# Optimization experiments

Hardware: AMD Instinct MI355X
Metric: run time of the kernel (lower is better)

## Reference

```python
"""Hybrid bidirectional encoder layer: parallel multi-scale pooling mixer + dilated sliding-window attention, merged by per-channel sigmoid gates, followed by a SwiGLU FFN and a final RMSNorm.

Inputs:  x_prompt (BATCH, SEQ, D_MODEL), x_sample (DEC_BATCH, DEC_SEQ, D_MODEL), plus per-layer weights stacked on a leading DEPTH axis.
Outputs: (y_prompt (BATCH, SEQ, D_MODEL), y_sample (DEC_BATCH, DEC_SEQ, D_MODEL)).
"""
import math
import jax, jax.numpy as jnp
from jax import lax
import numpy as np

D_MODEL = 1024
BATCH = 32
SEQ = 2048
DEPTH = 1
DEC_BATCH = 16
DEC_SEQ = 2048

HEAD_DIM = 64
HEADS_PER_GROUP = 4
ATTN_PATTERNS = ((128, 1), (512, 4), (2048, 16))
N_ATTN_HEADS = HEADS_PER_GROUP * len(ATTN_PATTERNS)
ATTN_WIDTH = N_ATTN_HEADS * HEAD_DIM
ATTN_OUT_WIDTH = HEADS_PER_GROUP * HEAD_DIM
ROPE_DIM = HEAD_DIM // 4
ROPE_THETA = 500000.0
POOL_WINDOWS = (2, 4, 8, 16)
POOL_WIDTH = D_MODEL // 2
POOL_GROUP = POOL_WIDTH // len(POOL_WINDOWS)
IN_WIDTH = POOL_WIDTH + 3 * ATTN_WIDTH
D_FF = -(-8 * D_MODEL // (3 * 256)) * 256
BLOCK_Q = 64
NORM_EPS = 1e-6


def rmsnorm(x, g):
    xf = x.astype(jnp.float32)
    y = xf * lax.rsqrt(jnp.mean(xf * xf, axis=-1, keepdims=True) + NORM_EPS) * g.astype(jnp.float32)
    return y.astype(x.dtype)


def partial_rope(t, pos):
    half = ROPE_DIM // 2
    inv = jnp.asarray(ROPE_THETA ** (-np.arange(half, dtype=np.float32) / half), dtype=jnp.float32)
    ang = pos[:, None] * inv[None, :]
    cos = jnp.cos(ang)[None, :, None, :]
    sin = jnp.sin(ang)[None, :, None, :]
    tf = t.astype(jnp.float32)
    x1 = tf[..., :half]
    x2 = tf[..., half:ROPE_DIM]
    rot = jnp.concatenate([x1 * cos - x2 * sin, x2 * cos + x1 * sin, tf[..., ROPE_DIM:]], axis=-1)
    return rot.astype(t.dtype)


def pool_mixer(u, maps, scale):
    B, S, _ = u.shape
    uf = u.astype(jnp.float32)
    c = jnp.pad(jnp.cumsum(uf, axis=1), ((0, 0), (1, 0), (0, 0)))
    pos = np.arange(S)
    outs = []
    for g, w in enumerate(POOL_WINDOWS):
        sl = slice(g * POOL_GROUP, (g + 1) * POOL_GROUP)
        lo = np.clip(pos - w // 2, 0, S)
        hi = np.clip(pos + w // 2, 0, S)
        cnt = jnp.asarray((hi - lo).astype(np.float32))[None, :, None]
        cg = c[..., sl]
        outs.append((cg[:, hi] - cg[:, lo]) / cnt - uf[..., sl])
    pooled = jnp.stack(outs, axis=2)
    mixed = jnp.einsum('bsgc,gcd->bsgd', pooled, maps.astype(jnp.float32)).reshape(B, S, POOL_WIDTH)
    return (mixed * scale.astype(jnp.float32)).astype(u.dtype)


def dilated_window_attention(q, k, v, window, dilation):
    B, S, H, E = q.shape
    d = dilation
    n = S // d
    R = (window // 2) // d
    qb = math.gcd(n, BLOCK_Q)
    nb = n // qb
    span = qb + 2 * R

    def to_sub(t):
        return t.reshape(B, n, d, H, E).transpose(0, 2, 1, 3, 4)

    qs = to_sub(q).reshape(B, d, nb, qb, H, E)
    pad = ((0, 0), (0, 0), (R, R), (0, 0), (0, 0))
    kp = jnp.pad(to_sub(k), pad)
    vp = jnp.pad(to_sub(v), pad)
    kidx = np.arange(nb)[:, None] * qb + np.arange(span)[None, :]
    kb = kp[:, :, kidx]
    vb = vp[:, :, kidx]
    s = jnp.einsum('bdnqhe,bdnkhe->bdnhqk', qs, kb, preferred_element_type=jnp.float32) * (E ** -0.5)
    rel = np.arange(span)[None, :] - R - np.arange(qb)[:, None]
    key_sub = kidx - R
    mask = (np.abs(rel) <= R)[None] & ((key_sub >= 0) & (key_sub < n))[:, None, :]
    s = jnp.where(jnp.asarray(mask)[None, None, :, None], s, -jnp.inf)
    m = jnp.max(s, axis=-1, keepdims=True)
    p = jnp.exp(s - m)
    den = jnp.sum(p, axis=-1, keepdims=True)
    o = jnp.einsum('bdnhqk,bdnkhe->bdnqhe', p, vb.astype(jnp.float32)) / den.transpose(0, 1, 2, 4, 3, 5)
    lse = (m + jnp.log(den))[..., 0].transpose(0, 1, 2, 4, 3)
    o = o.reshape(B, d, n, H, E).transpose(0, 2, 1, 3, 4).reshape(B, S, H, E)
    lse = lse.reshape(B, d, n, H).transpose(0, 2, 1, 3).reshape(B, S, H)
    return o, lse


def attention_branch(z_attn):
    B, S, _ = z_attn.shape
    q = z_attn[..., :ATTN_WIDTH].reshape(B, S, N_ATTN_HEADS, HEAD_DIM)
    k = z_attn[..., ATTN_WIDTH:2 * ATTN_WIDTH].reshape(B, S, N_ATTN_HEADS, HEAD_DIM)
    v = z_attn[..., 2 * ATTN_WIDTH:].reshape(B, S, N_ATTN_HEADS, HEAD_DIM)
    pos = jnp.arange(S, dtype=jnp.float32)
    q = partial_rope(q, pos)
    k = partial_rope(k, pos)
    outs, lses = [], []
    for g, (w, dil) in enumerate(ATTN_PATTERNS):
        hs = slice(g * HEADS_PER_GROUP, (g + 1) * HEADS_PER_GROUP)
        o, l = dilated_window_attention(q[:, :, hs], k[:, :, hs], v[:, :, hs], w, dil)
        outs.append(o)
        lses.append(l)
    outs = jnp.stack(outs, axis=0)
    alpha = jax.nn.softmax(jnp.stack(lses, axis=0), axis=0)
    merged = jnp.sum(alpha[..., None] * outs, axis=0).reshape(B, S, ATTN_OUT_WIDTH)
    return merged.astype(z_attn.dtype)


def encoder_forward(x, norm_mix, w_in, pool_maps, pool_scale, w_up_pool, w_up_attn, w_gate, b_gate,
                    w_out, norm_ffn, w_ffn_gate, w_ffn_up, w_ffn_down, norm_final):
    for l in range(DEPTH):
        h = rmsnorm(x, norm_mix[l])
        z = h @ w_in[l]
        a = pool_mixer(z[..., :POOL_WIDTH], pool_maps[l], pool_scale[l]) @ w_up_pool[l]
        b = attention_branch(z[..., POOL_WIDTH:]) @ w_up_attn[l]
        gates = jax.nn.sigmoid(h @ w_gate[l] + b_gate[l])
        g_a = gates[..., :D_MODEL]
        g_b = gates[..., D_MODEL:]
        x = x + (g_a * a + g_b * b) @ w_out[l]
        h = rmsnorm(x, norm_ffn[l])
        x = x + (jax.nn.silu(h @ w_ffn_gate[l]) * (h @ w_ffn_up[l])) @ w_ffn_down[l]
    return rmsnorm(x, norm_final)


def setup_inputs(seed: int = 0) -> dict:
    key = jax.random.key(seed)
    ks = jax.random.split(key, 18)
    f32 = jnp.float32

    def dense(k, shape, fan_in):
        return jax.random.normal(k, shape, f32) * (fan_in ** -0.5)

    def gain(k, shape):
        return 1.0 + 0.05 * jax.random.normal(k, shape, f32)

    return {
        "x_prompt": jax.random.normal(ks[0], (BATCH, SEQ, D_MODEL), f32),
        "x_sample": jax.random.normal(ks[1], (DEC_BATCH, DEC_SEQ, D_MODEL), f32),
        "norm_mix": gain(ks[2], (DEPTH, D_MODEL)),
        "w_in": dense(ks[3], (DEPTH, D_MODEL, IN_WIDTH), D_MODEL),
        "pool_maps": dense(ks[4], (DEPTH, len(POOL_WINDOWS), POOL_GROUP, POOL_GROUP), POOL_GROUP),
        "pool_scale": gain(ks[5], (DEPTH, POOL_WIDTH)),
        "w_up_pool": dense(ks[6], (DEPTH, POOL_WIDTH, D_MODEL), POOL_WIDTH),
        "w_up_attn": dense(ks[7], (DEPTH, ATTN_OUT_WIDTH, D_MODEL), ATTN_OUT_WIDTH),
        "w_gate": dense(ks[8], (DEPTH, D_MODEL, 2 * D_MODEL), D_MODEL),
        "b_gate": 0.02 * jax.random.normal(ks[9], (DEPTH, 2 * D_MODEL), f32),
        "w_out": dense(ks[10], (DEPTH, D_MODEL, D_MODEL), D_MODEL),
        "norm_ffn": gain(ks[11], (DEPTH, D_MODEL)),
        "w_ffn_gate": dense(ks[12], (DEPTH, D_MODEL, D_FF), D_MODEL),
        "w_ffn_up": dense(ks[13], (DEPTH, D_MODEL, D_FF), D_MODEL),
        "w_ffn_down": dense(ks[14], (DEPTH, D_FF, D_MODEL), D_FF),
        "norm_final": gain(ks[15], (D_MODEL,)),
    }


def reference(x_prompt, x_sample, norm_mix, w_in, pool_maps, pool_scale, w_up_pool, w_up_attn, w_gate, b_gate,
              w_out, norm_ffn, w_ffn_gate, w_ffn_up, w_ffn_down, norm_final):
    y_prompt = encoder_forward(x_prompt, norm_mix, w_in, pool_maps, pool_scale, w_up_pool, w_up_attn, w_gate,
                               b_gate, w_out, norm_ffn, w_ffn_gate, w_ffn_up, w_ffn_down, norm_final)
    y_sample = encoder_forward(x_sample, norm_mix, w_in, pool_maps, pool_scale, w_up_pool, w_up_attn, w_gate,
                               b_gate, w_out, norm_ffn, w_ffn_gate, w_ffn_up, w_ffn_down, norm_final)
    return (y_prompt, y_sample)
```

## Files before the change

### kernel.hip

```cpp
#include <hip/hip_runtime.h>
#include <cstdio>
#include <cstdint>
namespace pg8 {
#define PG8_LAS __attribute__((address_space(3)))
typedef unsigned short bf16_t;
typedef short bf16x8 __attribute__((ext_vector_type(8)));
typedef float f32x4 __attribute__((ext_vector_type(4)));
typedef unsigned u32x4 __attribute__((ext_vector_type(4)));
constexpr int BM = 256, BK = 64, HALF = 128, HTB = HALF * BK * 2  , STAGE_BYTES = 8 * HTB, NXCD = 8, WGM = 8;

__host__ __device__ __forceinline__ int lds_byte(int r, int c) { const int st = (r >> 4) * 2 + (c >> 5), rr = r & 15, cc = c & 31, ob = rr * 64 + cc * 2; return st * 1024 + (ob ^ (((ob >> 9) & 1) << 5)); }
__host__ __device__ __forceinline__ void stage_rc(int b, int& R, int& C) { const int st = b / 1024, sb = b % 1024, swz = sb ^ (((sb >> 9) & 1) << 5); R = (st >> 1) * 16 + swz / 64; C = (st & 1) * 32 + (swz % 64) / 2; }
__host__ __device__ __forceinline__ int perm32(int rho) { const int n = rho >> 4, i = rho & 15; return 8 * (i >> 2) + 4 * n + (i & 3); }

struct Unit { int pm, pn; };
struct Gemm { const bf16_t* A; const bf16_t* Bt; int M, N, K; };

struct StaticOrder {
    int nM, nN, nwg, G, c;
    __host__ __device__ void init(int M, int N, int G_, int c_) { nM = M / BM; nN = N / BM; nwg = nM * nN; G = G_; c = c_; }
    __host__ __device__ bool next(int i, Unit& u) const {
        const long L = (long)i * G + c; if (L >= nwg) return false;
        int wgid = (int)L; { const int q = nwg / NXCD, r = nwg % NXCD, xcd = wgid % NXCD, off = wgid / NXCD; wgid = (xcd < r ? xcd * (q + 1) : r * (q + 1) + (xcd - r) * q) + off; }
        const int nig = WGM * nN, gid = wgid / nig, fm = gid * WGM, gsz = (nM - fm) < WGM ? (nM - fm) : WGM;
        u.pm = fm + ((wgid % nig) % gsz); u.pn = (wgid % nig) / gsz; return true;
    }
    __device__ __forceinline__ void a_ready(const Unit&) const {}
    __device__ __forceinline__ void done(const Unit&) const {}
};

__device__ __forceinline__ unsigned cvt_pk_bf16(float lo, float hi) { unsigned r; asm volatile("v_cvt_pk_bf16_f32 %0, %1, %2" : "=v"(r) : "v"(lo), "v"(hi)); return r; }
typedef float f32x2 __attribute__((ext_vector_type(2)));
__device__ __forceinline__ f32x2 gelu_pk(f32x2 v) {
    const f32x2 av = __builtin_elementwise_abs(v), d = av * 0.2316418882f + 1.0f;
    f32x2 t; t.x = __builtin_amdgcn_rcpf(d.x); t.y = __builtin_amdgcn_rcpf(d.y);
    f32x2 q = t * 0.5307027145f + (-0.7265760135f); q = q * t + 0.7107068705f; q = q * t + (-0.142248368f); q = q * t + 0.127414796f; q = q * t;
    const f32x2 s = (v * v) * (-0.72134752044f);
    f32x2 e; e.x = __builtin_amdgcn_exp2f(s.x); e.y = __builtin_amdgcn_exp2f(s.y);
    const f32x2 m = v * (q * e), r = v - m;
    f32x2 o; o.x = v.x < 0.f ? m.x : r.x; o.y = v.y < 0.f ? m.y : r.y; return o;
}

template <int ACT  > struct EpiBf16 {
    static constexpr bool PERM = true, AFTER_DRAIN = false; static_assert(ACT == 0 || ACT == 1, "EpiBf16: ACT is 0 (none) or 1 (gelu_pk)");
    bf16_t* O; int ldc; const float* bias; int split_cols; size_t split_stride; float scale0;
    __device__ __forceinline__ void operator()(const f32x4 (&acc)[2][2][4][2], const Unit& u, int wr, int wc, int fr, int fq) const {
        const int row0 = u.pm * BM + wr * 64 + fr; int colt = u.pn * BM; bf16_t* base = O;
        float sc = 1.f; if (split_cols) { const int t = colt / split_cols; base += (size_t)t * split_stride; colt -= t * split_cols; if (t == 0) sc = scale0; }
        const int col0 = colt + wc * 32 + 8 * fq, bcol0 = u.pn * BM + wc * 32 + 8 * fq;
        f32x4 bv[2][2];
#pragma unroll
        for (int bj = 0; bj < 2; ++bj)
#pragma unroll
            for (int n = 0; n < 2; ++n) bv[bj][n] = bias ? *(const f32x4*)(bias + bcol0 + bj * HALF + 4 * n) : (f32x4){0.f, 0.f, 0.f, 0.f};
#pragma unroll
        for (int ai = 0; ai < 2; ++ai)
#pragma unroll
            for (int m = 0; m < 4; ++m) { bf16_t* rowp = base + (size_t)(row0 + ai * HALF + m * 16) * ldc + col0;
#pragma unroll
                for (int bj = 0; bj < 2; ++bj) { f32x4 v0 = acc[ai][bj][m][0] + bv[bj][0], v1 = acc[ai][bj][m][1] + bv[bj][1];
                    if (ACT == 1) { f32x2 a = gelu_pk((f32x2){v0[0], v0[1]}), b = gelu_pk((f32x2){v0[2], v0[3]}), c = gelu_pk((f32x2){v1[0], v1[1]}), d = gelu_pk((f32x2){v1[2], v1[3]});
                        v0 = (f32x4){a.x, a.y, b.x, b.y}; v1 = (f32x4){c.x, c.y, d.x, d.y}; }
                    v0 = v0 * sc; v1 = v1 * sc; u32x4 w; w.x = cvt_pk_bf16(v0[0], v0[1]); w.y = cvt_pk_bf16(v0[2], v0[3]); w.z = cvt_pk_bf16(v1[0], v1[1]); w.w = cvt_pk_bf16(v1[2], v1[3]);
                    *(u32x4*)(rowp + bj * HALF) = w; } }
    }
};
template <class Epi, class Sched, bool ALIGN_EPI = false, bool SP2 = false>
__device__ __forceinline__ void gemm_phase(PG8_LAS unsigned char* lds, const Gemm g, const Sched& S, const Epi& E) {
    const int tid = threadIdx.x, wid = __builtin_amdgcn_readfirstlane(tid >> 6), lane = tid & 63, wr = wid >> 2, wc = wid & 3, fr = lane & 15, fq = lane >> 4;
    const int K = g.K, nt = K / BK;
    unsigned voffA[2], voffB[2];
#pragma unroll
    for (int i = 0; i < 2; ++i) { int R, C; stage_rc(tid * 16 + i * 8192, R, C); const int Rb = Epi::PERM ? ((R & ~31) + perm32(R & 31)) : R;
        voffA[i] = (unsigned)(R * K + C) * 2u; voffB[i] = (unsigned)(Rb * K + C) * 2u; }
    const size_t kstep = (size_t)(BK * 2);
    const size_t hstep = (size_t)HALF * K * 2;
    const size_t tstep = 2 * hstep;
    const unsigned ldsw = (unsigned)wid * 1024u;
    const int aoff = lds_byte(wr * 64 + fr, fq * 8), boff = lds_byte(wc * 32 + fr, fq * 8);
#define PG8_SA(b, h) (((b) * 2 + (h)) * HTB)
#define PG8_SB(b, h) ((4 + (b) * 2 + (h)) * HTB)
#define PG8_STAGE(bufoff, gbase, voff) do { _Pragma("unroll") for (int _i = 0; _i < 2; ++_i) \
        __builtin_amdgcn_global_load_lds((const unsigned*)((const char*)(gbase) + (voff)[_i]), (PG8_LAS unsigned*)(lds + (bufoff) + ldsw + _i * 8192), 16, 0, 0); } while (0)
#define PG8_LDA(dst, b, h) do { _Pragma("unroll") for (int m = 0; m < 4; ++m) _Pragma("unroll") for (int k = 0; k < 2; ++k) dst[m][k] = *(const PG8_LAS bf16x8*)(lds + PG8_SA(b, h) + aoff + m * 2048 + k * 1024); } while (0)
#define PG8_LDB(dst, b, h) do { _Pragma("unroll") for (int n = 0; n < 2; ++n) _Pragma("unroll") for (int k = 0; k < 2; ++k) dst[n][k] = *(const PG8_LAS bf16x8*)(lds + PG8_SB(b, h) + boff + n * 2048 + k * 1024); } while (0)
#define PG8_MMA(ai, bj, At, Bt) do { __builtin_amdgcn_s_setprio(1); _Pragma("unroll") for (int m = 0; m < 4; ++m) _Pragma("unroll") for (int n = 0; n < 2; ++n) _Pragma("unroll") for (int k = 0; k < 2; ++k) \
        acc[ai][bj][m][n] = __builtin_amdgcn_mfma_f32_16x16x32_bf16(Bt[n][k], At[m][k], acc[ai][bj][m][n], 0, 0, 0); __builtin_amdgcn_s_setprio(0); } while (0)
#define PG8_WAIT_V(n) asm volatile("s_waitcnt vmcnt(" #n ")" ::: "memory")
#define PG8_WAIT_L(n) asm volatile("s_waitcnt lgkmcnt(" #n ")" ::: "memory")
#define PG8_BAR __builtin_amdgcn_s_barrier()
#define PG8_SCHED __builtin_amdgcn_sched_barrier(0)
    Unit cur, nxt; int ui = 0;
    if (!S.next(0, cur)) return;
    f32x4 acc[2][2][4][2];
#pragma unroll
    for (int a = 0; a < 2; ++a)
#pragma unroll
        for (int b = 0; b < 2; ++b)
#pragma unroll
            for (int m = 0; m < 4; ++m)
#pragma unroll
                for (int n = 0; n < 2; ++n) acc[a][b][m][n] = (f32x4){0.f, 0.f, 0.f, 0.f};
    bf16x8 At[4][2], B0[2][2], B1[2][2];
    const char* cA = (const char*)g.A + (size_t)cur.pm * tstep; const char* cB = (const char*)g.Bt + (size_t)cur.pn * tstep;
    S.a_ready(cur);
    if constexpr (SP2) {
        PG8_STAGE(PG8_SB(0, 0), cB, voffB); PG8_STAGE(PG8_SB(0, 1), cB + hstep, voffB); PG8_STAGE(PG8_SA(0, 0), cA, voffA); PG8_STAGE(PG8_SA(0, 1), cA + hstep, voffA);
        if (wr == 1) PG8_BAR;
        PG8_WAIT_V(2); PG8_BAR;
        PG8_STAGE(PG8_SB(1, 0), cB + kstep, voffB); PG8_STAGE(PG8_SA(1, 0), cA + kstep, voffA); PG8_STAGE(PG8_SB(1, 1), cB + hstep + kstep, voffB);
        PG8_WAIT_V(6); PG8_BAR;
    } else {
        PG8_STAGE(PG8_SB(0, 0), cB, voffB); PG8_STAGE(PG8_SA(0, 0), cA, voffA); PG8_STAGE(PG8_SB(0, 1), cB + hstep, voffB); PG8_STAGE(PG8_SA(0, 1), cA + hstep, voffA);
        if (wr == 1) PG8_BAR;
        PG8_WAIT_V(4); PG8_BAR;
        PG8_STAGE(PG8_SB(1, 0), cB + kstep, voffB); PG8_STAGE(PG8_SA(1, 0), cA + kstep, voffA); PG8_STAGE(PG8_SB(1, 1), cB + hstep + kstep, voffB);
        PG8_WAIT_V(6); PG8_BAR;
    }
    for (;;) {
        const bool has_next = S.next(ui + 1, nxt);
        const char* nA = has_next ? (const char*)g.A + (size_t)nxt.pm * tstep : cA; const char* nB = has_next ? (const char*)g.Bt + (size_t)nxt.pn * tstep : cB;
_Pragma("unroll 1")
        for (int t = 0; t < nt; t += 2) {
            const bool last = (t == nt - 2);
            const char* a1 = cA + (size_t)(t + 1) * kstep;
            const char* a2 = last ? nA : cA + (size_t)(t + 2) * kstep; const char* b2 = last ? nB : cB + (size_t)(t + 2) * kstep;
            const char* a3 = a2 + kstep; const char* b3 = b2 + kstep;
            if (last && has_next) S.a_ready(nxt);
            if constexpr (SP2) {
            PG8_LDB(B0, 0, 0); PG8_LDB(B1, 0, 1); PG8_SCHED; PG8_LDA(At, 0, 0); PG8_STAGE(PG8_SA(1, 1), a1 + hstep, voffA);
            PG8_WAIT_V(8); PG8_WAIT_L(0); PG8_BAR; PG8_MMA(0, 0, At, B0); PG8_MMA(0, 1, At, B1); PG8_BAR; PG8_SCHED;
            PG8_LDA(At, 0, 1); PG8_STAGE(PG8_SB(0, 0), b2, voffB); PG8_STAGE(PG8_SB(0, 1), b2 + hstep, voffB); PG8_STAGE(PG8_SA(0, 0), a2, voffA);
            PG8_WAIT_V(8); PG8_WAIT_L(0); PG8_BAR; PG8_MMA(1, 0, At, B0); PG8_MMA(1, 1, At, B1); PG8_BAR; PG8_SCHED;
            PG8_LDB(B0, 1, 0); PG8_LDB(B1, 1, 1); PG8_SCHED; PG8_LDA(At, 1, 0); PG8_STAGE(PG8_SA(0, 1), a2 + hstep, voffA);
            PG8_WAIT_V(8); PG8_WAIT_L(0); PG8_BAR; PG8_MMA(0, 0, At, B0); PG8_MMA(0, 1, At, B1); PG8_BAR; PG8_SCHED;
            PG8_LDA(At, 1, 1); PG8_STAGE(PG8_SB(1, 0), b3, voffB); PG8_STAGE(PG8_SB(1, 1), b3 + hstep, voffB); PG8_STAGE(PG8_SA(1, 0), a3, voffA);
            PG8_WAIT_V(8); PG8_WAIT_L(0); PG8_BAR; PG8_MMA(1, 0, At, B0); PG8_MMA(1, 1, At, B1); PG8_BAR; PG8_SCHED;
            } else {
            PG8_LDB(B0, 0, 0); PG8_SCHED; PG8_LDA(At, 0, 0); PG8_STAGE(PG8_SA(1, 1), a1 + hstep, voffA);
            PG8_WAIT_L(8); PG8_BAR; PG8_WAIT_L(0); PG8_MMA(0, 0, At, B0); PG8_BAR; PG8_SCHED;
            PG8_LDB(B1, 0, 1); PG8_STAGE(PG8_SB(0, 0), b2, voffB);
            PG8_BAR; PG8_WAIT_L(0); PG8_MMA(0, 1, At, B1); PG8_BAR;
            PG8_LDA(At, 0, 1); PG8_STAGE(PG8_SA(0, 0), a2, voffA);
            PG8_BAR; PG8_WAIT_L(0); PG8_MMA(1, 0, At, B0); PG8_BAR; PG8_SCHED;
            PG8_STAGE(PG8_SB(0, 1), b2 + hstep, voffB);
            PG8_WAIT_V(6); PG8_BAR; PG8_MMA(1, 1, At, B1); PG8_BAR;
            PG8_LDB(B0, 1, 0); PG8_SCHED; PG8_LDA(At, 1, 0); PG8_STAGE(PG8_SA(0, 1), a2 + hstep, voffA);
            PG8_WAIT_L(8); PG8_BAR; PG8_WAIT_L(0); PG8_MMA(0, 0, At, B0); PG8_BAR; PG8_SCHED;
            PG8_LDB(B1, 1, 1); PG8_STAGE(PG8_SB(1, 0), b3, voffB);
            PG8_BAR; PG8_WAIT_L(0); PG8_MMA(0, 1, At, B1); PG8_BAR;
            PG8_LDA(At, 1, 1); PG8_STAGE(PG8_SA(1, 0), a3, voffA);
            PG8_BAR; PG8_WAIT_L(0); PG8_MMA(1, 0, At, B0); PG8_BAR; PG8_SCHED;
            PG8_STAGE(PG8_SB(1, 1), b3 + hstep, voffB);
            PG8_WAIT_V(6); PG8_BAR; PG8_MMA(1, 1, At, B1); PG8_BAR;
            }
        }
        if constexpr (ALIGN_EPI) { if (wr == 0) PG8_BAR; }
        if constexpr (!Epi::AFTER_DRAIN) { E(acc, cur, wr, wc, fr, fq); S.done(cur); }
        if (!has_next) break;
#pragma unroll
        for (int a = 0; a < 2; ++a)
#pragma unroll
            for (int b = 0; b < 2; ++b)
#pragma unroll
                for (int m = 0; m < 4; ++m)
#pragma unroll
                    for (int n = 0; n < 2; ++n) acc[a][b][m][n] = (f32x4){0.f, 0.f, 0.f, 0.f};
        cur = nxt; cA = nA; cB = nB; ++ui;
        if constexpr (ALIGN_EPI) { if (wr == 1) PG8_BAR; }
    }
    PG8_WAIT_V(0);
    if constexpr (!ALIGN_EPI) { if (wr == 0) PG8_BAR; }
    PG8_BAR;
    if constexpr (Epi::AFTER_DRAIN) { E.fused(acc, cur, wr, wc, fr, fq, lds, wid, lane); S.done(cur); }
#undef PG8_SA
#undef PG8_SB
#undef PG8_STAGE
#undef PG8_LDA
#undef PG8_LDB
#undef PG8_MMA
#undef PG8_WAIT_V
#undef PG8_WAIT_L
#undef PG8_BAR
#undef PG8_SCHED
}
}

#include <hip/hip_cooperative_groups.h>
namespace cg = cooperative_groups;

#ifndef MK_ONE_LAUNCH
#define MK_ONE_LAUNCH 1
#endif

#define LAS __attribute__((address_space(3)))
typedef unsigned short bf16;
typedef float f32x4 __attribute__((ext_vector_type(4)));
typedef float f32x16 __attribute__((ext_vector_type(16)));
typedef unsigned u32x4 __attribute__((ext_vector_type(4)));
typedef unsigned u32x2 __attribute__((ext_vector_type(2)));
typedef short bf16x8 __attribute__((ext_vector_type(8)));
typedef short s16x4 __attribute__((ext_vector_type(4)));

constexpr int NWAVES = 8;
constexpr int SEQ = 2048, DM = 1024, NB = 48, T = NB * SEQ;
constexpr int ZW = 2816, GW = 2048, FF = 2816;
constexpr int N1 = ZW + GW;
constexpr float EPS = 1e-6f;
constexpr int LDS_BYTES = 147456, RING_BYTES = 131072;

constexpr size_t MiB = 1u << 20;
constexpr size_t WS_W1T = 1 * MiB, WS_WPT = 11 * MiB, WS_WUAT = 12 * MiB, WS_WOT = 13 * MiB, WS_WGUT = 15 * MiB, WS_WDT = 26 * MiB;
constexpr size_t WS_ROPE = 32 * MiB, WS_SSQ2 = 34 * MiB;
constexpr size_t WS_XB = 48 * MiB;
constexpr size_t WS_POOLED = WS_XB, WS_MERGED = WS_XB + 96 * MiB;
constexpr size_t WS_Z = 240 * MiB;
constexpr size_t WS_END = 768 * MiB;

__device__ __forceinline__ unsigned f2bf(float f) { unsigned u = __builtin_bit_cast(unsigned, f); return (u + 0x7fffu + ((u >> 16) & 1u)) >> 16; }
__device__ __forceinline__ unsigned pk2(float lo, float hi) { return f2bf(lo) | (f2bf(hi) << 16); }
__device__ __forceinline__ float bflo(unsigned w) { return __builtin_bit_cast(float, w << 16); }
__device__ __forceinline__ float bfhi(unsigned w) { return __builtin_bit_cast(float, w & 0xffff0000u); }
__device__ __forceinline__ float wave_sum(float v) {
#pragma unroll
    for (int o = 1; o < 64; o <<= 1) v += __shfl_xor(v, o);
    return v;
}
__device__ __forceinline__ float sigmoidf_(float x) { return 1.0f / (1.0f + __expf(-x)); }

namespace ep {
using pg8::Unit; using pg8::cvt_pk_bf16;
constexpr int BM = 256, HALF = 128;

__device__ __forceinline__ u32x4 pack8(const f32x4 v0, const f32x4 v1) {
    u32x4 w; w.x = cvt_pk_bf16(v0[0], v0[1]); w.y = cvt_pk_bf16(v0[2], v0[3]); w.z = cvt_pk_bf16(v1[0], v1[1]); w.w = cvt_pk_bf16(v1[2], v1[3]); return w;
}
__device__ __forceinline__ void unpack8(const u32x4 w, f32x4& v0, f32x4& v1) {
    v0 = (f32x4){bflo(w.x), bfhi(w.x), bflo(w.y), bfhi(w.y)}; v1 = (f32x4){bflo(w.z), bfhi(w.z), bflo(w.w), bfhi(w.w)};
}

struct EpiZG {
    static constexpr bool PERM = true, AFTER_DRAIN = false;
    bf16* Z; bf16* G; const float* bias; const float* rope;
    __device__ __forceinline__ void operator()(const f32x4 (&acc)[2][2][4][2], const Unit& u, int wr, int wc, int fr, int fq) const {
        const int row0 = u.pm * BM + wr * 64 + fr;
        const int cl = wc * 32 + 8 * fq;
        if (u.pn >= 11) {
            const int gc0 = (u.pn - 11) * BM + cl;
            f32x4 bv[2][2];
#pragma unroll
            for (int bj = 0; bj < 2; ++bj)
#pragma unroll
                for (int n = 0; n < 2; ++n) bv[bj][n] = *(const f32x4*)(bias + gc0 + bj * HALF + 4 * n);
#pragma unroll
            for (int ai = 0; ai < 2; ++ai)
#pragma unroll
                for (int m = 0; m < 4; ++m) { bf16* rowp = G + (size_t)(row0 + ai * HALF + m * 16) * GW + gc0;
#pragma unroll
                    for (int bj = 0; bj < 2; ++bj) { f32x4 v0 = acc[ai][bj][m][0] + bv[bj][0], v1 = acc[ai][bj][m][1] + bv[bj][1];
#pragma unroll
                        for (int j = 0; j < 4; ++j) { v0[j] = sigmoidf_(v0[j]); v1[j] = sigmoidf_(v1[j]); }
                        *(u32x4*)(rowp + bj * HALF) = pack8(v0, v1); }
                    asm volatile("" ::: "memory"); }
        } else {
            const int zc0 = u.pn * BM + cl;
            const bool rope_tile = (u.pn >= 2 && u.pn < 8);
            const float sc = (u.pn >= 2 && u.pn < 5) ? 0.125f : 1.0f;
            if (rope_tile && !(wc & 1)) {
                const float sgn = (fq == 0) ? -1.0f : 1.0f; const bool act = fq < 2;
#pragma unroll
                for (int ai = 0; ai < 2; ++ai)
#pragma unroll
                    for (int m = 0; m < 4; ++m) { const int row = row0 + ai * HALF + m * 16; const f32x4* tp = (const f32x4*)(rope + (row & (SEQ - 1)) * 16);
                        const f32x4 c0 = tp[0], c1 = tp[1], s0 = tp[2] * sgn, s1 = tp[3] * sgn;
                        bf16* rowp = Z + (size_t)row * ZW + zc0;
#pragma unroll
                        for (int bj = 0; bj < 2; ++bj) { f32x4 v0 = acc[ai][bj][m][0], v1 = acc[ai][bj][m][1], p0, p1;
#pragma unroll
                            for (int j = 0; j < 4; ++j) { p0[j] = __shfl_xor(v0[j], 16); p1[j] = __shfl_xor(v1[j], 16); }
                            if (act) { v0 = v0 * c0 + p0 * s0; v1 = v1 * c1 + p1 * s1; }
                            v0 = v0 * sc; v1 = v1 * sc;
                            *(u32x4*)(rowp + bj * HALF) = pack8(v0, v1); }
                        asm volatile("" ::: "memory"); }
            } else {
#pragma unroll
                for (int ai = 0; ai < 2; ++ai)
#pragma unroll
                    for (int m = 0; m < 4; ++m) { bf16* rowp = Z + (size_t)(row0 + ai * HALF + m * 16) * ZW + zc0;
#pragma unroll
                        for (int bj = 0; bj < 2; ++bj) *(u32x4*)(rowp + bj * HALF) = pack8(acc[ai][bj][m][0] * sc, acc[ai][bj][m][1] * sc); }
            }
        }
    }
};

template <int SECOND> struct EpiGate {
    static constexpr bool PERM = true, AFTER_DRAIN = false;
    bf16* MB; const bf16* G;
    __device__ __forceinline__ void operator()(const f32x4 (&acc)[2][2][4][2], const Unit& u, int wr, int wc, int fr, int fq) const {
        const int row0 = u.pm * BM + wr * 64 + fr, col0 = u.pn * BM + wc * 32 + 8 * fq;
#pragma unroll
        for (int ai = 0; ai < 2; ++ai)
#pragma unroll
            for (int m = 0; m < 4; ++m) { const size_t row = (size_t)(row0 + ai * HALF + m * 16);
#pragma unroll
                for (int bj = 0; bj < 2; ++bj) { const int c = col0 + bj * HALF;
                    const u32x4 gw = *(const u32x4*)(G + row * GW + SECOND * DM + c); f32x4 g0, g1; unpack8(gw, g0, g1);
                    f32x4 v0 = acc[ai][bj][m][0] * g0, v1 = acc[ai][bj][m][1] * g1;
                    if (SECOND) { const u32x4 tw = *(const u32x4*)(MB + row * DM + c); f32x4 t0, t1; unpack8(tw, t0, t1); v0 += t0; v1 += t1; }
                    *(u32x4*)(MB + row * DM + c) = pack8(v0, v1); }
                asm volatile("" ::: "memory"); }
    }
};

template <int FIRST> struct EpiRes {
    static constexpr bool PERM = true, AFTER_DRAIN = false;
    const float* base_lo; const float* base_hi; float* out; bf16* XB_; float* ssq;
    __device__ __forceinline__ void operator()(const f32x4 (&acc)[2][2][4][2], const Unit& u, int wr, int wc, int fr, int fq) const {
        const int row0 = u.pm * BM + wr * 64 + fr, col0 = u.pn * BM + wc * 32 + 8 * fq;
        const float* base = (u.pm < 256) ? base_lo : base_hi;
#pragma unroll
        for (int ai = 0; ai < 2; ++ai)
#pragma unroll
            for (int m = 0; m < 4; ++m) { const size_t row = (size_t)(row0 + ai * HALF + m * 16); float q = 0.f;
#pragma unroll
                for (int bj = 0; bj < 2; ++bj) { const size_t off = row * DM + col0 + bj * HALF;
                    const f32x4 b0 = *(const f32x4*)(base + off), b1 = *(const f32x4*)(base + off + 4);
                    const f32x4 v0 = acc[ai][bj][m][0] + b0, v1 = acc[ai][bj][m][1] + b1;
                    *(f32x4*)(out + off) = v0; *(f32x4*)(out + off + 4) = v1;
                    if (FIRST) { *(u32x4*)(XB_ + off) = pack8(v0, v1);
                        q += (v0[0] * v0[0] + v0[1] * v0[1]) + (v0[2] * v0[2] + v0[3] * v0[3]) + (v1[0] * v1[0] + v1[1] * v1[1]) + (v1[2] * v1[2] + v1[3] * v1[3]); } }
                if (FIRST) { q += __shfl_xor(q, 16); q += __shfl_xor(q, 32); if (fq == 0) ssq[row * 16 + u.pn * 4 + wc] = q; }
                asm volatile("" ::: "memory"); }
    }
};

struct EpiSwiGLU {
    static constexpr bool PERM = true, AFTER_DRAIN = false;
    bf16* ACT; const float* ssq;
    __device__ __forceinline__ void operator()(const f32x4 (&acc)[2][2][4][2], const Unit& u, int wr, int wc, int fr, int fq) const {
        const int row0 = u.pm * BM + wr * 64 + fr, col0 = u.pn * HALF + wc * 32 + 8 * fq;
#pragma unroll
        for (int ai = 0; ai < 2; ++ai)
#pragma unroll
            for (int m = 0; m < 4; ++m) { const size_t row = (size_t)(row0 + ai * HALF + m * 16);
                const f32x4* sp = (const f32x4*)(ssq + row * 16); const f32x4 s4 = (sp[0] + sp[1]) + (sp[2] + sp[3]);
                const float rstd = 1.0f / sqrtf(((s4[0] + s4[1]) + (s4[2] + s4[3])) * (1.0f / DM) + EPS);
                f32x4 g0 = acc[ai][0][m][0] * rstd, g1 = acc[ai][0][m][1] * rstd, u0 = acc[ai][1][m][0] * rstd, u1 = acc[ai][1][m][1] * rstd;
#pragma unroll
                for (int j = 0; j < 4; ++j) { g0[j] = g0[j] * sigmoidf_(g0[j]) * u0[j]; g1[j] = g1[j] * sigmoidf_(g1[j]) * u1[j]; }
                *(u32x4*)(ACT + row * FF + col0) = pack8(g0, g1);
                asm volatile("" ::: "memory"); }
    }
};
}

__device__ __forceinline__ void p0_transpose_item(const float* W, int K, int N, bf16* WT, int mode, int row_off, const float* gain, LAS float* scr, int item, int lane) {
    const int nblk = N / 32, kb = item / nblk, nb = item % nblk, k0 = 64 * kb, n0 = 32 * nb;
#pragma unroll 8
    for (int i = 0; i < 32; ++i) { const int kk = 2 * i + (lane >> 5); const float g = gain ? gain[k0 + kk] : 1.0f; scr[kk * 33 + (lane & 31)] = W[(size_t)(k0 + kk) * N + n0 + (lane & 31)] * g; }
    asm volatile("s_waitcnt lgkmcnt(0)" ::: "memory");
    const int c = lane & 7;
#pragma unroll
    for (int j = 0; j < 4; ++j) { const int n = (lane >> 3) + 8 * j; const LAS float* s = scr + (8 * c) * 33 + n;
        u32x4 o; o.x = pk2(s[0 * 33], s[1 * 33]); o.y = pk2(s[2 * 33], s[3 * 33]); o.z = pk2(s[4 * 33], s[5 * 33]); o.w = pk2(s[6 * 33], s[7 * 33]);
        const int col = n0 + n; const int orow = (mode ? (((col >> 7) << 8) + (col & 127)) : col) + row_off;
        *(u32x4*)(WT + (size_t)orow * K + k0 + 8 * c) = o; }
    asm volatile("s_waitcnt lgkmcnt(0)" ::: "memory");
}

#define MFMA32(a, b, c) __builtin_amdgcn_mfma_f32_32x32x16_bf16((a), (b), (c), 0, 0, 0)
__device__ __forceinline__ int crow(int reg, int h) { return (reg & 3) + 8 * (reg >> 2) + 4 * h; }
__device__ __forceinline__ bf16x8 pack_step(const f32x16& x, int s) {
    u32x4 p;
    asm volatile("v_cvt_pk_bf16_f32 %0, %4, %5\n\tv_cvt_pk_bf16_f32 %1, %6, %7\n\tv_cvt_pk_bf16_f32 %2, %8, %9\n\tv_cvt_pk_bf16_f32 %3, %10, %11\n\ts_nop 1"
                 : "=&v"(p[0]), "=&v"(p[1]), "=&v"(p[2]), "=&v"(p[3])
                 : "v"(x[8 * s]), "v"(x[8 * s + 1]), "v"(x[8 * s + 2]), "v"(x[8 * s + 3]), "v"(x[8 * s + 4]), "v"(x[8 * s + 5]), "v"(x[8 * s + 6]), "v"(x[8 * s + 7]));
    return __builtin_bit_cast(bf16x8, p);
}
__device__ __forceinline__ void tr_read4(unsigned a, s16x4& lo0, s16x4& hi0, s16x4& lo1, s16x4& hi1) {
    asm volatile("ds_read_b64_tr_b16 %0, %4\n\tds_read_b64_tr_b16 %1, %4 offset:1152\n\tds_read_b64_tr_b16 %2, %4 offset:64\n\tds_read_b64_tr_b16 %3, %4 offset:1216\n\ts_waitcnt lgkmcnt(0)"
                 : "=&v"(lo0), "=&v"(hi0), "=&v"(lo1), "=&v"(hi1) : "v"(a) : "memory");
}
constexpr int AT_OPITCH = 144, AT_LSE_OFF = 512 * AT_OPITCH, AT_VST_OFF = AT_LSE_OFF + 2048, AT_VPITCH = 144, AT_VST_BYTES = 32 * AT_VPITCH;
static_assert(AT_VST_OFF + NWAVES * AT_VST_BYTES <= RING_BYTES, "attention LDS");
static_assert(8 * AT_VPITCH == 1152, "tr_read4 offsets");

__device__ __forceinline__ void attn_unit(LAS unsigned char* lds, const bf16* Z, bf16* MERGED, int b, int hq, int chunk, int wid, int lane, int tid) {
    const int r32 = lane & 31, h = lane >> 5;
    const bf16* zb = Z + (size_t)b * SEQ * ZW;
    LAS unsigned char* vst = lds + AT_VST_OFF + wid * AT_VST_BYTES;
    LAS float* LSE = (LAS float*)(lds + AT_LSE_OFF);
    const float NEG = -INFINITY;
#pragma unroll 1
    for (int g = 0; g < 3; ++g) {
        const int sh = 2 * g, d = 1 << sh, bpr = 16 >> sh, n = SEQ >> sh, hg = 4 * g + hq;
#pragma unroll 1
        for (int wbi = 0; wbi < 2; ++wbi) {
            const int wb = wid * 2 + wbi, r = wb / bpr, q0 = chunk * (512 >> sh) + 32 * (wb % bpr);
            const int qtok = (q0 + r32) * d + r;
            bf16x8 qf[4];
            { const u32x4* qp = (const u32x4*)(zb + (size_t)qtok * ZW + 512 + hg * 64 + 8 * h);
#pragma unroll
              for (int s = 0; s < 4; ++s) qf[s] = __builtin_bit_cast(bf16x8, qp[2 * s]); }
            f32x16 S[5];
#pragma unroll
            for (int c = 0; c < 5; ++c) {
                const int j0 = q0 - 64 + 32 * c;
                if (j0 >= 0 && j0 < n) {
                    const int ktok = (j0 + r32) * d + r;
                    const u32x4* kp = (const u32x4*)(zb + (size_t)ktok * ZW + 1280 + hg * 64 + 8 * h);
                    bf16x8 kf[4];
#pragma unroll
                    for (int s = 0; s < 4; ++s) kf[s] = __builtin_bit_cast(bf16x8, kp[2 * s]);
                    f32x16 a;
#pragma unroll
                    for (int i = 0; i < 16; ++i) a[i] = 0.f;
#pragma unroll
                    for (int s = 0; s < 4; ++s) a = MFMA32(kf[s], qf[s], a);
                    if (c == 0) {
#pragma unroll
                        for (int i = 0; i < 16; ++i) if (crow(i, h) < r32) a[i] = NEG;
                    }
                    if (c == 4) {
#pragma unroll
                        for (int i = 0; i < 16; ++i) if (crow(i, h) > r32) a[i] = NEG;
                    }
                    S[c] = a;
                } else {
#pragma unroll
                    for (int i = 0; i < 16; ++i) S[c][i] = NEG;
                }
            }
            float mx = NEG;
#pragma unroll
            for (int c = 0; c < 5; ++c)
#pragma unroll
                for (int i = 0; i < 16; ++i) mx = fmaxf(mx, S[c][i]);
            mx = fmaxf(mx, __shfl_xor(mx, 32));
            float den = 0.f;
#pragma unroll
            for (int c = 0; c < 5; ++c)
#pragma unroll
                for (int i = 0; i < 16; ++i) { const float p = __expf(S[c][i] - mx); S[c][i] = p; den += p; }
            den += __shfl_xor(den, 32);
            f32x16 O0, O1;
#pragma unroll
            for (int i = 0; i < 16; ++i) { O0[i] = 0.f; O1[i] = 0.f; }
            const unsigned trbase = (unsigned)(size_t)vst + (4 * h + ((lane & 15) >> 2)) * AT_VPITCH + 32 * ((lane >> 4) & 1) + 8 * (lane & 3);
#pragma unroll
            for (int c = 0; c < 5; ++c) {
                const int j0 = q0 - 64 + 32 * c;
                if (j0 >= 0 && j0 < n) {
                    const int vtok = (j0 + (lane >> 1)) * d + r;
                    const u32x4* vp = (const u32x4*)(zb + (size_t)vtok * ZW + 2048 + hg * 64 + (lane & 1) * 32);
                    u32x4 v4[4];
#pragma unroll
                    for (int i = 0; i < 4; ++i) v4[i] = vp[i];
                    LAS u32x4* vw = (LAS u32x4*)(vst + (lane >> 1) * AT_VPITCH + (lane & 1) * 64);
#pragma unroll
                    for (int i = 0; i < 4; ++i) vw[i] = v4[i];
                    asm volatile("s_waitcnt lgkmcnt(0)" ::: "memory");
#pragma unroll
                    for (int s = 0; s < 2; ++s) {
                        const bf16x8 pf = pack_step(S[c], s);
                        s16x4 lo0, hi0, lo1, hi1;
                        tr_read4(trbase + 16 * s * AT_VPITCH, lo0, hi0, lo1, hi1);
                        const bf16x8 va0 = __builtin_shufflevector(lo0, hi0, 0, 1, 2, 3, 4, 5, 6, 7), va1 = __builtin_shufflevector(lo1, hi1, 0, 1, 2, 3, 4, 5, 6, 7);
                        O0 = MFMA32(va0, pf, O0); O1 = MFMA32(va1, pf, O1);
                    }
                }
            }
            const float inv = 1.0f / den, lse = mx + __logf(den);
            const int tokidx = qtok - chunk * 512;
            LAS unsigned char* orow = lds + tokidx * AT_OPITCH + 8 * h;
            float wo = 0.f, wn = inv, lnew = lse;
            if (g > 0) { const float lold = LSE[tokidx]; const float mxl = fmaxf(lold, lse); lnew = mxl + __logf(__expf(lold - mxl) + __expf(lse - mxl)); wo = __expf(lold - lnew); wn = __expf(lse - lnew) * inv; }
#pragma unroll
            for (int dt = 0; dt < 2; ++dt)
#pragma unroll
                for (int a4 = 0; a4 < 4; ++a4) {
                    LAS u32x2* p = (LAS u32x2*)(orow + dt * 64 + a4 * 16);
                    f32x4 v;
#pragma unroll
                    for (int j = 0; j < 4; ++j) v[j] = (dt ? O1[4 * a4 + j] : O0[4 * a4 + j]) * wn;
                    if (g > 0) { const u32x2 ow = *p; v[0] += wo * bflo(ow.x); v[1] += wo * bfhi(ow.x); v[2] += wo * bflo(ow.y); v[3] += wo * bfhi(ow.y); }
                    u32x2 nw; nw.x = pk2(v[0], v[1]); nw.y = pk2(v[2], v[3]); *p = nw;
                }
            if (h == 0) LSE[tokidx] = lnew;
        }
        __syncthreads();
    }
    bf16* mo = MERGED + ((size_t)b * SEQ + chunk * 512) * 256 + hq * 64;
#pragma unroll
    for (int it = 0; it < 8; ++it) { const int idx = tid + 512 * it, tok = idx >> 3, pc = idx & 7;
        const u32x4 w = *(const LAS u32x4*)(lds + tok * AT_OPITCH + pc * 16);
        *(u32x4*)(mo + (size_t)tok * 256 + pc * 8) = w; }
    __syncthreads();
}

__device__ __forceinline__ void pool_unit(LAS unsigned char* lds, const bf16* Z, bf16* POOLED, int b, int t0, int wid, int lane, int tid) {
    const bf16* zb = Z + (size_t)b * SEQ * ZW;
    for (int rr = wid; rr < 80; rr += NWAVES) { const int t = t0 - 8 + rr;
        if (t >= 0 && t < SEQ) *(LAS u32x4*)(lds + rr * 1024 + lane * 16) = *(const u32x4*)(zb + (size_t)t * ZW + lane * 8); }
    __syncthreads();
#pragma unroll 1
    for (int k = 0; k < 8; ++k) { const int idx = tid + 512 * k, tl = idx >> 6, cu = idx & 63, t = t0 + tl, hw = 1 << (cu >> 4);
        const int lo = (t - hw) < 0 ? 0 : (t - hw), hi = (t + hw) > SEQ ? SEQ : (t + hw);
        f32x4 s0 = (f32x4){0.f, 0.f, 0.f, 0.f}, s1 = s0;
        for (int j = lo; j < hi; ++j) { const u32x4 w = *(const LAS u32x4*)(lds + (j - t0 + 8) * 1024 + cu * 16); f32x4 a0, a1; ep::unpack8(w, a0, a1); s0 += a0; s1 += a1; }
        const float ic = 1.0f / (float)(hi - lo);
        const u32x4 w = *(const LAS u32x4*)(lds + (tl + 8) * 1024 + cu * 16); f32x4 a0, a1; ep::unpack8(w, a0, a1);
        s0 = s0 * ic - a0; s1 = s1 * ic - a1;
        u32x4 o; o.x = pk2(s0[0], s0[1]); o.y = pk2(s0[2], s0[3]); o.z = pk2(s1[0], s1[1]); o.w = pk2(s1[2], s1[3]);
        *(u32x4*)(POOLED + ((size_t)b * SEQ + t) * 512 + cu * 8) = o; }
    __syncthreads();
}

struct Args { const float* in[16]; float* out; unsigned char* ws; int ph_lo, ph_hi; };

__global__ void __launch_bounds__(NWAVES * 64, 2) mk_fwd(Args args) {
    extern __shared__ __attribute__((aligned(16))) unsigned char lds_raw[];
    LAS unsigned char* lds = (LAS unsigned char*)lds_raw;
    cg::grid_group grid = cg::this_grid();
    const int tid = threadIdx.x, lane = tid & 63, wid = __builtin_amdgcn_readfirstlane(tid >> 6);
    const int G = gridDim.x, bx = blockIdx.x;
    const int vcu = (G % 8 == 0) ? (bx % 8) * (G / 8) + bx / 8 : bx;
    unsigned char* ws = args.ws;
    bf16* W1T = (bf16*)(ws + WS_W1T); bf16* WPT = (bf16*)(ws + WS_WPT); bf16* WUAT = (bf16*)(ws + WS_WUAT); bf16* WOT = (bf16*)(ws + WS_WOT);
    bf16* WGUT = (bf16*)(ws + WS_WGUT); bf16* WDT = (bf16*)(ws + WS_WDT);
    float* ROPE = (float*)(ws + WS_ROPE); float* SSQ2 = (float*)(ws + WS_SSQ2);
    bf16* XB = (bf16*)(ws + WS_XB); bf16* POOLED = (bf16*)(ws + WS_POOLED); bf16* MERGED = (bf16*)(ws + WS_MERGED);
    bf16* Z = (bf16*)(ws + WS_Z); bf16* MB = Z; bf16* ACT = Z;
    float* OUT = args.out; bf16* GB = (bf16*)args.out;
    const int lo = args.ph_lo, hi = args.ph_hi;
#ifndef PH_MASK
#define PH_MASK 255
#endif
#define IN(k) (((PH_MASK >> (k)) & 1) && lo <= (k) && (k) < hi)
#define SEAM(k) do { if (IN(k) && IN((k) + 1)) grid.sync(); } while (0)

    if (IN(0)) {
        LAS float* scr = (LAS float*)(lds + wid * 16384);
        const int gw = vcu * NWAVES + wid, NGW = G * NWAVES;
        constexpr int I_IN = (DM / 64) * (ZW / 32), I_G = (DM / 64) * (GW / 32), I_UA = (256 / 64) * (DM / 32), I_O = (DM / 64) * (DM / 32), I_F = (DM / 64) * (FF / 32), I_D = (FF / 64) * (DM / 32);
        constexpr int NITEMS = I_IN + I_G + I_UA + I_O + 2 * I_F + I_D;
        for (int it = gw; it < NITEMS; it += NGW) {
            int r = it;
            if (r < I_IN) { p0_transpose_item(args.in[3], DM, ZW, W1T, 0, 0, args.in[2], scr, r, lane); continue; } r -= I_IN;
            if (r < I_G) { p0_transpose_item(args.in[8], DM, GW, W1T, 0, ZW, args.in[2], scr, r, lane); continue; } r -= I_G;
            if (r < I_UA) { p0_transpose_item(args.in[7], 256, DM, WUAT, 0, 0, nullptr, scr, r, lane); continue; } r -= I_UA;
            if (r < I_O) { p0_transpose_item(args.in[10], DM, DM, WOT, 0, 0, nullptr, scr, r, lane); continue; } r -= I_O;
            if (r < I_F) { p0_transpose_item(args.in[12], DM, FF, WGUT, 1, 0, args.in[11], scr, r, lane); continue; } r -= I_F;
            if (r < I_F) { p0_transpose_item(args.in[13], DM, FF, WGUT, 1, 128, args.in[11], scr, r, lane); continue; } r -= I_F;
            p0_transpose_item(args.in[14], FF, DM, WDT, 0, 0, nullptr, scr, r, lane);
        }
        for (int it = vcu; it < 128; it += G) { const int g = it >> 5, cb = (it >> 1) & 15, n = (it & 1) * 512 + tid;
            const float* maps = args.in[4] + (size_t)(g * 128 + cb * 8) * 128; const float* sc = args.in[5] + g * 128; const float* wu = args.in[6] + (size_t)g * 128 * DM + n;
            float a[8];
#pragma unroll
            for (int ci = 0; ci < 8; ++ci) a[ci] = 0.f;
            for (int dd = 0; dd < 128; ++dd) { const float w = wu[(size_t)dd * DM] * sc[dd];
#pragma unroll
                for (int ci = 0; ci < 8; ++ci) a[ci] += maps[ci * 128 + dd] * w; }
            u32x4 o; o.x = pk2(a[0], a[1]); o.y = pk2(a[2], a[3]); o.z = pk2(a[4], a[5]); o.w = pk2(a[6], a[7]);
            *(u32x4*)(WPT + (size_t)n * 512 + g * 128 + cb * 8) = o; }
        for (int i = vcu * 512 + tid; i < SEQ * 8; i += G * 512) { const int pos = i >> 3, f = i & 7;
            const float invf = exp2f(-(float)f * (18.931568569324174f / 8.0f));
            const double rev = (double)pos * (double)invf * 0.15915494309189535; const float fr_ = (float)(rev - __builtin_rint(rev));
            const float sn = __builtin_amdgcn_sinf(fr_), cs = __builtin_amdgcn_cosf(fr_);
            ROPE[pos * 16 + f] = cs; ROPE[pos * 16 + 8 + f] = sn; }
        for (int m = gw; m < T; m += NGW) {
            const float* xrow = (m < 32 * SEQ) ? args.in[0] + (size_t)m * DM : args.in[1] + (size_t)(m - 32 * SEQ) * DM;
            const f32x4* xr = (const f32x4*)xrow + lane; f32x4 v[4]; float s = 0.f;
#pragma unroll
            for (int j = 0; j < 4; ++j) { v[j] = xr[64 * j]; s += (v[j].x * v[j].x + v[j].y * v[j].y) + (v[j].z * v[j].z + v[j].w * v[j].w); }
            const float rstd = 1.0f / sqrtf(wave_sum(s) * (1.0f / DM) + EPS);
            u32x2* o8 = (u32x2*)(XB + (size_t)m * DM) + lane;
#pragma unroll
            for (int j = 0; j < 4; ++j) { u32x2 w; w.x = pk2(v[j].x * rstd, v[j].y * rstd); w.y = pk2(v[j].z * rstd, v[j].w * rstd); o8[64 * j] = w; }
        }
        __syncthreads();
    }
    SEAM(0);
    if (IN(1)) {
        pg8::Gemm g{XB, W1T, T, N1, DM}; pg8::StaticOrder S; S.init(T, N1, G, bx);
        ep::EpiZG E{Z, GB, args.in[9], ROPE};
        pg8::gemm_phase<ep::EpiZG, pg8::StaticOrder, true, true>(lds, g, S, E);
    }
    SEAM(1);
    if (IN(2)) {
        for (int u = vcu; u < NB * 16; u += G) attn_unit(lds, Z, MERGED, u >> 4, (u >> 2) & 3, u & 3, wid, lane, tid);
        for (int u = vcu; u < NB * 32; u += G) pool_unit(lds, Z, POOLED, u >> 5, (u & 31) * 64, wid, lane, tid);
    }
    SEAM(2);
    if (IN(3)) {
        { pg8::Gemm g{POOLED, WPT, T, DM, 512}; pg8::StaticOrder S; S.init(T, DM, G, bx); ep::EpiGate<0> E{MB, GB};
          pg8::gemm_phase<ep::EpiGate<0>, pg8::StaticOrder, true, true>(lds, g, S, E); }
        { pg8::Gemm g{MERGED, WUAT, T, DM, 256}; pg8::StaticOrder S; S.init(T, DM, G, bx); ep::EpiGate<1> E{MB, GB};
          pg8::gemm_phase<ep::EpiGate<1>, pg8::StaticOrder, true, true>(lds, g, S, E); }
    }
    SEAM(3);
    if (IN(4)) {
        pg8::Gemm g{MB, WOT, T, DM, DM}; pg8::StaticOrder S; S.init(T, DM, G, bx);
        ep::EpiRes<1> E{args.in[0], args.in[1] - (size_t)32 * SEQ * DM, OUT, XB, SSQ2};
        pg8::gemm_phase<ep::EpiRes<1>, pg8::StaticOrder, true, true>(lds, g, S, E);
    }
    SEAM(4);
    if (IN(5)) {
        pg8::Gemm g{XB, WGUT, T, 2 * FF, DM}; pg8::StaticOrder S; S.init(T, 2 * FF, G, bx);
        ep::EpiSwiGLU E{ACT, SSQ2};
        pg8::gemm_phase<ep::EpiSwiGLU, pg8::StaticOrder, true, true>(lds, g, S, E);
    }
    SEAM(5);
    if (IN(6)) {
        pg8::Gemm g{ACT, WDT, T, DM, FF}; pg8::StaticOrder S; S.init(T, DM, G, bx);
        ep::EpiRes<0> E{OUT, OUT, OUT, nullptr, nullptr};
        pg8::gemm_phase<ep::EpiRes<0>, pg8::StaticOrder, true, true>(lds, g, S, E);
    }
    SEAM(6);
    if (IN(7)) {
        const int gw = vcu * NWAVES + wid, NGW = G * NWAVES;
        const f32x4* gp = (const f32x4*)args.in[15] + lane; f32x4 gn[4];
#pragma unroll
        for (int j = 0; j < 4; ++j) gn[j] = gp[64 * j];
        for (int m = gw; m < T; m += NGW) { f32x4* xr = (f32x4*)(OUT + (size_t)m * DM) + lane; f32x4 v[4]; float s = 0.f;
#pragma unroll
            for (int j = 0; j < 4; ++j) { v[j] = xr[64 * j]; s += (v[j].x * v[j].x + v[j].y * v[j].y) + (v[j].z * v[j].z + v[j].w * v[j].w); }
            const float rstd = 1.0f / sqrtf(wave_sum(s) * (1.0f / DM) + EPS);
#pragma unroll
            for (int j = 0; j < 4; ++j) xr[64 * j] = v[j] * rstd * gn[j]; }
    }
#undef IN
#undef SEAM
}

extern "C" void kernel_launch(void* const* d_in, const int* in_sizes, int n_in, void* d_out, int out_size, void* d_ws, size_t ws_size, hipStream_t stream) {
    static int grid = 0;
    if (grid == 0) {
        if (n_in != 16 || in_sizes[0] != 32 * SEQ * DM || in_sizes[1] != 16 * SEQ * DM || out_size != T * DM || ws_size < WS_END) {
            fprintf(stderr, "kernel_launch: unexpected shapes (n_in %d out %d ws %zu)\n", n_in, out_size, ws_size); grid = -1; return; }
        int dev = 0, cus = 0, per_cu = 0;
        hipGetDevice(&dev); hipDeviceGetAttribute(&cus, hipDeviceAttributeMultiprocessorCount, dev);
        hipFuncSetAttribute((const void*)mk_fwd, hipFuncAttributeMaxDynamicSharedMemorySize, LDS_BYTES);
        hipOccupancyMaxActiveBlocksPerMultiprocessor(&per_cu, (const void*)mk_fwd, NWAVES * 64, LDS_BYTES);
        (void)hipGetLastError();
        if (per_cu < 1) per_cu = 1;
        grid = cus * 1;
    }
    if (grid < 0) return;
    Args a{};
    for (int i = 0; i < 16; ++i) a.in[i] = (const float*)d_in[i];
    a.out = (float*)d_out; a.ws = (unsigned char*)d_ws;
#if MK_ONE_LAUNCH
    a.ph_lo = 0; a.ph_hi = 8;
    void* kargs[] = {&a};
    hipError_t e = hipLaunchCooperativeKernel((const void*)mk_fwd, dim3(grid), dim3(NWAVES * 64), kargs, LDS_BYTES, stream);
    if (e != hipSuccess) fprintf(stderr, "cooperative launch failed: %s (grid %d)\n", hipGetErrorString(e), grid);
#else
    for (int p = 0; p < 8; ++p) { a.ph_lo = p; a.ph_hi = p + 1; hipLaunchKernelGGL(mk_fwd, dim3(grid), dim3(NWAVES * 64), LDS_BYTES, stream, a); }
#endif
}
```

Before: 4.046 ms.

## Fuse final RMSNorm into down-proj epilogue, preload residual into accumulators, batch epilogue loads

The separate final RMSNorm phase is removed. The down-projection GEMM epilogue now computes per-row sums of squares, exchanges them across the four N-tiles through global slots and a spin counter, and normalizes in place. Residual GEMMs preload the residual into the accumulators through a new INIT hook instead of adding it in the epilogue. The SSQ reduction is done in LDS, shrinking the stored layout from 16 to 4 floats per row. The gate, rope, attention-K, transpose and input-norm loops are restructured to issue their loads in batches. A REPS/grid.sync wrapper is also added. The cross-workgroup spin wait risks deadlock if the four N-tiles of a row block are not co-resident, and the timeout break could silently produce wrong output.

```diff
diff --git a/kernel.hip b/kernel.hip
--- a/kernel.hip
+++ b/kernel.hip
@@ -93,6 +93,7 @@
     Unit cur, nxt; int ui = 0;
     if (!S.next(0, cur)) return;
     f32x4 acc[2][2][4][2];
+    if constexpr (Epi::INIT) E.init(acc, cur, wr, wc, fr, fq); else {
 #pragma unroll
     for (int a = 0; a < 2; ++a)
 #pragma unroll
@@ -101,6 +102,7 @@
             for (int m = 0; m < 4; ++m)
 #pragma unroll
                 for (int n = 0; n < 2; ++n) acc[a][b][m][n] = (f32x4){0.f, 0.f, 0.f, 0.f};
+    }
     bf16x8 At[4][2], B0[2][2], B1[2][2];
     const char* cA = (const char*)g.A + (size_t)cur.pm * tstep; const char* cB = (const char*)g.Bt + (size_t)cur.pn * tstep;
     S.a_ready(cur);
@@ -158,6 +160,7 @@
         if constexpr (ALIGN_EPI) { if (wr == 0) PG8_BAR; }
         if constexpr (!Epi::AFTER_DRAIN) { E(acc, cur, wr, wc, fr, fq); S.done(cur); }
         if (!has_next) break;
+        if constexpr (Epi::INIT) E.init(acc, nxt, wr, wc, fr, fq); else {
 #pragma unroll
         for (int a = 0; a < 2; ++a)
 #pragma unroll
@@ -166,6 +169,7 @@
                 for (int m = 0; m < 4; ++m)
 #pragma unroll
                     for (int n = 0; n < 2; ++n) acc[a][b][m][n] = (f32x4){0.f, 0.f, 0.f, 0.f};
+        }
         cur = nxt; cA = nA; cB = nB; ++ui;
         if constexpr (ALIGN_EPI) { if (wr == 1) PG8_BAR; }
     }
@@ -211,7 +215,7 @@
 
 constexpr size_t MiB = 1u << 20;
 constexpr size_t WS_W1T = 1 * MiB, WS_WPT = 11 * MiB, WS_WUAT = 12 * MiB, WS_WOT = 13 * MiB, WS_WGUT = 15 * MiB, WS_WDT = 26 * MiB;
-constexpr size_t WS_ROPE = 32 * MiB, WS_SSQ2 = 34 * MiB;
+constexpr size_t WS_ROPE = 32 * MiB, WS_SSQ2 = 34 * MiB, WS_SLOTS = 40 * MiB, WS_CNT = 44 * MiB;
 constexpr size_t WS_XB = 48 * MiB;
 constexpr size_t WS_POOLED = WS_XB, WS_MERGED = WS_XB + 96 * MiB;
 constexpr size_t WS_Z = 240 * MiB;
@@ -240,7 +244,7 @@
 }
 
 struct EpiZG {
-    static constexpr bool PERM = true, AFTER_DRAIN = false;
+    static constexpr bool PERM = true, AFTER_DRAIN = false, INIT = false;
     bf16* Z; bf16* G; const float* bias; const float* rope;
     __device__ __forceinline__ void operator()(const f32x4 (&acc)[2][2][4][2], const Unit& u, int wr, int wc, int fr, int fq) const {
         const int row0 = u.pm * BM + wr * 64 + fr;
@@ -269,10 +273,15 @@
             if (rope_tile && !(wc & 1)) {
                 const float sgn = (fq == 0) ? -1.0f : 1.0f; const bool act = fq < 2;
 #pragma unroll
-                for (int ai = 0; ai < 2; ++ai)
-#pragma unroll
-                    for (int m = 0; m < 4; ++m) { const int row = row0 + ai * HALF + m * 16; const f32x4* tp = (const f32x4*)(rope + (row & (SEQ - 1)) * 16);
-                        const f32x4 c0 = tp[0], c1 = tp[1], s0 = tp[2] * sgn, s1 = tp[3] * sgn;
+                for (int am = 0; am < 4; ++am) { const int ai = am >> 1;
+                    f32x4 tb[2][4];
+#pragma unroll
+                    for (int mm = 0; mm < 2; ++mm) { const int m = (am & 1) * 2 + mm; const int row = row0 + ai * HALF + m * 16; const f32x4* tp = (const f32x4*)(rope + (row & (SEQ - 1)) * 16);
+#pragma unroll
+                        for (int k = 0; k < 4; ++k) tb[mm][k] = tp[k]; }
+#pragma unroll
+                    for (int mm = 0; mm < 2; ++mm) { const int m = (am & 1) * 2 + mm; const int row = row0 + ai * HALF + m * 16;
+                        const f32x4 c0 = tb[mm][0], c1 = tb[mm][1], s0 = tb[mm][2] * sgn, s1 = tb[mm][3] * sgn;
                         bf16* rowp = Z + (size_t)row * ZW + zc0;
 #pragma unroll
                         for (int bj = 0; bj < 2; ++bj) { f32x4 v0 = acc[ai][bj][m][0], v1 = acc[ai][bj][m][1], p0, p1;
@@ -280,8 +289,8 @@
                             for (int j = 0; j < 4; ++j) { p0[j] = __shfl_xor(v0[j], 16); p1[j] = __shfl_xor(v1[j], 16); }
                             if (act) { v0 = v0 * c0 + p0 * s0; v1 = v1 * c1 + p1 * s1; }
                             v0 = v0 * sc; v1 = v1 * sc;
-                            *(u32x4*)(rowp + bj * HALF) = pack8(v0, v1); }
-                        asm volatile("" ::: "memory"); }
+                            *(u32x4*)(rowp + bj * HALF) = pack8(v0, v1); } }
+                    asm volatile("" ::: "memory"); }
             } else {
 #pragma unroll
                 for (int ai = 0; ai < 2; ++ai)
@@ -295,70 +304,147 @@
 };
 
 template <int SECOND> struct EpiGate {
-    static constexpr bool PERM = true, AFTER_DRAIN = false;
+    static constexpr bool PERM = true, AFTER_DRAIN = false, INIT = false;
     bf16* MB; const bf16* G;
     __device__ __forceinline__ void operator()(const f32x4 (&acc)[2][2][4][2], const Unit& u, int wr, int wc, int fr, int fq) const {
         const int row0 = u.pm * BM + wr * 64 + fr, col0 = u.pn * BM + wc * 32 + 8 * fq;
 #pragma unroll
+        for (int am = 0; am < 4; ++am) { const int ai = am >> 1;
+            u32x4 gw[2][2], tw[2][2];
+#pragma unroll
+            for (int mm = 0; mm < 2; ++mm) { const int m = (am & 1) * 2 + mm; const size_t row = (size_t)(row0 + ai * HALF + m * 16);
+#pragma unroll
+                for (int bj = 0; bj < 2; ++bj) { gw[mm][bj] = *(const u32x4*)(G + row * GW + SECOND * DM + col0 + bj * HALF); if (SECOND) tw[mm][bj] = *(const u32x4*)(MB + row * DM + col0 + bj * HALF); } }
+#pragma unroll
+            for (int mm = 0; mm < 2; ++mm) { const int m = (am & 1) * 2 + mm; const size_t row = (size_t)(row0 + ai * HALF + m * 16);
+#pragma unroll
+                for (int bj = 0; bj < 2; ++bj) { f32x4 g0, g1; unpack8(gw[mm][bj], g0, g1);
+                    f32x4 v0 = acc[ai][bj][m][0] * g0, v1 = acc[ai][bj][m][1] * g1;
+                    if (SECOND) { f32x4 t0, t1; unpack8(tw[mm][bj], t0, t1); v0 += t0; v1 += t1; }
+                    *(u32x4*)(MB + row * DM + col0 + bj * HALF) = pack8(v0, v1); } }
+            asm volatile("" ::: "memory"); }
+    }
+};
+
+template <int FIRST> struct EpiRes {
+    static constexpr bool PERM = true, AFTER_DRAIN = false, INIT = true;
+    const float* base_lo; const float* base_hi; float* out; bf16* XB_; float* ssq; LAS float* red;
+    __device__ __forceinline__ void init(f32x4 (&acc)[2][2][4][2], const Unit& u, int wr, int wc, int fr, int fq) const {
+        const int row0 = u.pm * BM + wr * 64 + fr, col0 = u.pn * BM + wc * 32 + 8 * fq;
+        const float* base = (u.pm < 256) ? base_lo : base_hi;
+#pragma unroll
         for (int ai = 0; ai < 2; ++ai)
 #pragma unroll
-            for (int m = 0; m < 4; ++m) { const size_t row = (size_t)(row0 + ai * HALF + m * 16);
-#pragma unroll
-                for (int bj = 0; bj < 2; ++bj) { const int c = col0 + bj * HALF;
-                    const u32x4 gw = *(const u32x4*)(G + row * GW + SECOND * DM + c); f32x4 g0, g1; unpack8(gw, g0, g1);
-                    f32x4 v0 = acc[ai][bj][m][0] * g0, v1 = acc[ai][bj][m][1] * g1;
-                    if (SECOND) { const u32x4 tw = *(const u32x4*)(MB + row * DM + c); f32x4 t0, t1; unpack8(tw, t0, t1); v0 += t0; v1 += t1; }
-                    *(u32x4*)(MB + row * DM + c) = pack8(v0, v1); }
-                asm volatile("" ::: "memory"); }
-    }
-};
-
-template <int FIRST> struct EpiRes {
-    static constexpr bool PERM = true, AFTER_DRAIN = false;
-    const float* base_lo; const float* base_hi; float* out; bf16* XB_; float* ssq;
+            for (int m = 0; m < 4; ++m)
+#pragma unroll
+                for (int bj = 0; bj < 2; ++bj) { const size_t off = (size_t)(row0 + ai * HALF + m * 16) * DM + col0 + bj * HALF;
+                    acc[ai][bj][m][0] = *(const f32x4*)(base + off); acc[ai][bj][m][1] = *(const f32x4*)(base + off + 4); }
+    }
     __device__ __forceinline__ void operator()(const f32x4 (&acc)[2][2][4][2], const Unit& u, int wr, int wc, int fr, int fq) const {
         const int row0 = u.pm * BM + wr * 64 + fr, col0 = u.pn * BM + wc * 32 + 8 * fq;
-        const float* base = (u.pm < 256) ? base_lo : base_hi;
 #pragma unroll
         for (int ai = 0; ai < 2; ++ai)
 #pragma unroll
             for (int m = 0; m < 4; ++m) { const size_t row = (size_t)(row0 + ai * HALF + m * 16); float q = 0.f;
 #pragma unroll
                 for (int bj = 0; bj < 2; ++bj) { const size_t off = row * DM + col0 + bj * HALF;
-                    const f32x4 b0 = *(const f32x4*)(base + off), b1 = *(const f32x4*)(base + off + 4);
-                    const f32x4 v0 = acc[ai][bj][m][0] + b0, v1 = acc[ai][bj][m][1] + b1;
+                    const f32x4 v0 = acc[ai][bj][m][0], v1 = acc[ai][bj][m][1];
                     *(f32x4*)(out + off) = v0; *(f32x4*)(out + off + 4) = v1;
                     if (FIRST) { *(u32x4*)(XB_ + off) = pack8(v0, v1);
                         q += (v0[0] * v0[0] + v0[1] * v0[1]) + (v0[2] * v0[2] + v0[3] * v0[3]) + (v1[0] * v1[0] + v1[1] * v1[1]) + (v1[2] * v1[2] + v1[3] * v1[3]); } }
-                if (FIRST) { q += __shfl_xor(q, 16); q += __shfl_xor(q, 32); if (fq == 0) ssq[row * 16 + u.pn * 4 + wc] = q; }
-                asm volatile("" ::: "memory"); }
+                if (FIRST) { q += __shfl_xor(q, 16); q += __shfl_xor(q, 32); if (fq == 0) red[wc * 256 + ai * HALF + wr * 64 + m * 16 + fr] = q; } }
+        if (FIRST) {
+            asm volatile("s_waitcnt lgkmcnt(0)" ::: "memory"); __builtin_amdgcn_s_barrier(); asm volatile("" ::: "memory");
+            const int t = threadIdx.x;
+            if (t < 256) ssq[(size_t)(u.pm * BM + t) * 4 + u.pn] = (red[t] + red[256 + t]) + (red[512 + t] + red[768 + t]);
+        }
     }
 };
 
+struct EpiFinal {
+    static constexpr bool PERM = true, AFTER_DRAIN = false, INIT = true;
+    float* out; const float* gfin; unsigned* slots; unsigned* cnt; LAS float* red;
+    __device__ __forceinline__ void init(f32x4 (&acc)[2][2][4][2], const Unit& u, int wr, int wc, int fr, int fq) const {
+        const int row0 = u.pm * BM + wr * 64 + fr, col0 = u.pn * BM + wc * 32 + 8 * fq;
+#pragma unroll
+        for (int ai = 0; ai < 2; ++ai)
+#pragma unroll
+            for (int m = 0; m < 4; ++m)
+#pragma unroll
+                for (int bj = 0; bj < 2; ++bj) { const size_t off = (size_t)(row0 + ai * HALF + m * 16) * DM + col0 + bj * HALF;
+                    acc[ai][bj][m][0] = *(const f32x4*)(out + off); acc[ai][bj][m][1] = *(const f32x4*)(out + off + 4); }
+    }
+    __device__ __forceinline__ void operator()(const f32x4 (&acc)[2][2][4][2], const Unit& u, int wr, int wc, int fr, int fq) const {
+        const int row0 = u.pm * BM + wr * 64 + fr, col0 = u.pn * BM + wc * 32 + 8 * fq, t = threadIdx.x;
+#pragma unroll
+        for (int ai = 0; ai < 2; ++ai)
+#pragma unroll
+            for (int m = 0; m < 4; ++m) { float q = 0.f;
+#pragma unroll
+                for (int bj = 0; bj < 2; ++bj) { const f32x4 v0 = acc[ai][bj][m][0], v1 = acc[ai][bj][m][1];
+                    q += (v0[0] * v0[0] + v0[1] * v0[1]) + (v0[2] * v0[2] + v0[3] * v0[3]) + (v1[0] * v1[0] + v1[1] * v1[1]) + (v1[2] * v1[2] + v1[3] * v1[3]); }
+                q += __shfl_xor(q, 16); q += __shfl_xor(q, 32); if (fq == 0) red[wc * 256 + ai * HALF + wr * 64 + m * 16 + fr] = q; }
+        asm volatile("s_waitcnt lgkmcnt(0)" ::: "memory"); __builtin_amdgcn_s_barrier(); asm volatile("" ::: "memory");
+        if (t < 256) { const float s = (red[t] + red[256 + t]) + (red[512 + t] + red[768 + t]);
+            __hip_atomic_store(slots + (size_t)(u.pm * BM + t) * 4 + u.pn, __builtin_bit_cast(unsigned, s), __ATOMIC_RELAXED, __HIP_MEMORY_SCOPE_AGENT); }
+        asm volatile("s_waitcnt vmcnt(0)" ::: "memory");
+        __builtin_amdgcn_s_barrier(); asm volatile("" ::: "memory");
+        if (t == 0) { unsigned* c = cnt + 64 * u.pm;
+            __hip_atomic_fetch_add(c, 1u, __ATOMIC_RELAXED, __HIP_MEMORY_SCOPE_AGENT);
+            unsigned sp = 0;
+            while (__hip_atomic_load(c, __ATOMIC_RELAXED, __HIP_MEMORY_SCOPE_AGENT) < 4u) { __builtin_amdgcn_s_sleep(1); if (++sp > (1u << 24)) break; }
+            __builtin_amdgcn_fence(__ATOMIC_ACQUIRE, "agent"); }
+        asm volatile("s_waitcnt vmcnt(0) lgkmcnt(0)" ::: "memory"); __builtin_amdgcn_s_barrier(); asm volatile("" ::: "memory");
+        if (t < 256) { const unsigned* sl = slots + (size_t)(u.pm * BM + t) * 4; float s = 0.f;
+#pragma unroll
+            for (int k = 0; k < 4; ++k) s += __builtin_bit_cast(float, __hip_atomic_load(sl + k, __ATOMIC_RELAXED, __HIP_MEMORY_SCOPE_AGENT));
+            red[1024 + t] = 1.0f / sqrtf(s * (1.0f / DM) + EPS); }
+        asm volatile("s_waitcnt lgkmcnt(0)" ::: "memory"); __builtin_amdgcn_s_barrier(); asm volatile("" ::: "memory");
+        f32x4 gv[2][2];
+#pragma unroll
+        for (int bj = 0; bj < 2; ++bj)
+#pragma unroll
+            for (int n = 0; n < 2; ++n) gv[bj][n] = *(const f32x4*)(gfin + col0 + bj * HALF + 4 * n);
+#pragma unroll
+        for (int ai = 0; ai < 2; ++ai)
+#pragma unroll
+            for (int m = 0; m < 4; ++m) { const int rl = ai * HALF + wr * 64 + m * 16 + fr; const float r = red[1024 + rl];
+#pragma unroll
+                for (int bj = 0; bj < 2; ++bj) { const size_t off = (size_t)(u.pm * BM + rl) * DM + col0 + bj * HALF;
+                    *(f32x4*)(out + off) = acc[ai][bj][m][0] * r * gv[bj][0]; *(f32x4*)(out + off + 4) = acc[ai][bj][m][1] * r * gv[bj][1]; } }
+    }
+};
+
 struct EpiSwiGLU {
-    static constexpr bool PERM = true, AFTER_DRAIN = false;
+    static constexpr bool PERM = true, AFTER_DRAIN = false, INIT = false;
     bf16* ACT; const float* ssq;
     __device__ __forceinline__ void operator()(const f32x4 (&acc)[2][2][4][2], const Unit& u, int wr, int wc, int fr, int fq) const {
         const int row0 = u.pm * BM + wr * 64 + fr, col0 = u.pn * HALF + wc * 32 + 8 * fq;
+        f32x4 sv[2][4];
 #pragma unroll
         for (int ai = 0; ai < 2; ++ai)
 #pragma unroll
-            for (int m = 0; m < 4; ++m) { const size_t row = (size_t)(row0 + ai * HALF + m * 16);
-                const f32x4* sp = (const f32x4*)(ssq + row * 16); const f32x4 s4 = (sp[0] + sp[1]) + (sp[2] + sp[3]);
+            for (int m = 0; m < 4; ++m) sv[ai][m] = *(const f32x4*)(ssq + (size_t)(row0 + ai * HALF + m * 16) * 4);
+#pragma unroll
+        for (int ai = 0; ai < 2; ++ai)
+#pragma unroll
+            for (int m = 0; m < 4; ++m) { const size_t row = (size_t)(row0 + ai * HALF + m * 16); const f32x4 s4 = sv[ai][m];
                 const float rstd = 1.0f / sqrtf(((s4[0] + s4[1]) + (s4[2] + s4[3])) * (1.0f / DM) + EPS);
                 f32x4 g0 = acc[ai][0][m][0] * rstd, g1 = acc[ai][0][m][1] * rstd, u0 = acc[ai][1][m][0] * rstd, u1 = acc[ai][1][m][1] * rstd;
 #pragma unroll
                 for (int j = 0; j < 4; ++j) { g0[j] = g0[j] * sigmoidf_(g0[j]) * u0[j]; g1[j] = g1[j] * sigmoidf_(g1[j]) * u1[j]; }
-                *(u32x4*)(ACT + row * FF + col0) = pack8(g0, g1);
-                asm volatile("" ::: "memory"); }
+                *(u32x4*)(ACT + row * FF + col0) = pack8(g0, g1); }
     }
 };
 }
 
 __device__ __forceinline__ void p0_transpose_item(const float* W, int K, int N, bf16* WT, int mode, int row_off, const float* gain, LAS float* scr, int item, int lane) {
     const int nblk = N / 32, kb = item / nblk, nb = item % nblk, k0 = 64 * kb, n0 = 32 * nb;
-#pragma unroll 8
-    for (int i = 0; i < 32; ++i) { const int kk = 2 * i + (lane >> 5); const float g = gain ? gain[k0 + kk] : 1.0f; scr[kk * 33 + (lane & 31)] = W[(size_t)(k0 + kk) * N + n0 + (lane & 31)] * g; }
+    { f32x4 wv[8]; float gv[8];
+#pragma unroll
+      for (int i = 0; i < 8; ++i) { const int kk = (lane >> 3) + 8 * i; wv[i] = *(const f32x4*)(W + (size_t)(k0 + kk) * N + n0 + (lane & 7) * 4); gv[i] = gain ? gain[k0 + kk] : 1.0f; }
+#pragma unroll
+      for (int i = 0; i < 8; ++i) { const int kk = (lane >> 3) + 8 * i; LAS float* d = scr + kk * 33 + (lane & 7) * 4; d[0] = wv[i].x * gv[i]; d[1] = wv[i].y * gv[i]; d[2] = wv[i].z * gv[i]; d[3] = wv[i].w * gv[i]; } }
     asm volatile("s_waitcnt lgkmcnt(0)" ::: "memory");
     const int c = lane & 7;
 #pragma unroll
@@ -399,39 +485,34 @@
         for (int wbi = 0; wbi < 2; ++wbi) {
             const int wb = wid * 2 + wbi, r = wb / bpr, q0 = chunk * (512 >> sh) + 32 * (wb % bpr);
             const int qtok = (q0 + r32) * d + r;
-            bf16x8 qf[4];
+            bf16x8 qf[4], kf[5][4];
             { const u32x4* qp = (const u32x4*)(zb + (size_t)qtok * ZW + 512 + hg * 64 + 8 * h);
 #pragma unroll
               for (int s = 0; s < 4; ++s) qf[s] = __builtin_bit_cast(bf16x8, qp[2 * s]); }
+#pragma unroll
+            for (int c = 0; c < 5; ++c) { int j = q0 - 64 + 32 * c + r32; j = j < 0 ? 0 : (j >= n ? n - 1 : j);
+                const u32x4* kp = (const u32x4*)(zb + (size_t)(j * d + r) * ZW + 1280 + hg * 64 + 8 * h);
+#pragma unroll
+                for (int s = 0; s < 4; ++s) kf[c][s] = __builtin_bit_cast(bf16x8, kp[2 * s]); }
             f32x16 S[5];
 #pragma unroll
             for (int c = 0; c < 5; ++c) {
-                const int j0 = q0 - 64 + 32 * c;
-                if (j0 >= 0 && j0 < n) {
-                    const int ktok = (j0 + r32) * d + r;
-                    const u32x4* kp = (const u32x4*)(zb + (size_t)ktok * ZW + 1280 + hg * 64 + 8 * h);
-                    bf16x8 kf[4];
-#pragma unroll
-                    for (int s = 0; s < 4; ++s) kf[s] = __builtin_bit_cast(bf16x8, kp[2 * s]);
-                    f32x16 a;
-#pragma unroll
-                    for (int i = 0; i < 16; ++i) a[i] = 0.f;
-#pragma unroll
-                    for (int s = 0; s < 4; ++s) a = MFMA32(kf[s], qf[s], a);
-                    if (c == 0) {
-#pragma unroll
-                        for (int i = 0; i < 16; ++i) if (crow(i, h) < r32) a[i] = NEG;
-                    }
-                    if (c == 4) {
-#pragma unroll
-                        for (int i = 0; i < 16; ++i) if (crow(i, h) > r32) a[i] = NEG;
-                    }
-                    S[c] = a;
-                } else {
-#pragma unroll
-                    for (int i = 0; i < 16; ++i) S[c][i] = NEG;
-                }
+                const int j0 = q0 - 64 + 32 * c; const bool tv = (j0 >= 0 && j0 < n);
+                f32x16 a;
+#pragma unroll
+                for (int i = 0; i < 16; ++i) a[i] = 0.f;
+#pragma unroll
+                for (int s = 0; s < 4; ++s) a = MFMA32(kf[c][s], qf[s], a);
+#pragma unroll
+                for (int i = 0; i < 16; ++i) { bool ok = tv; if (c == 0) ok = ok && (crow(i, h) >= r32); if (c == 4) ok = ok && (crow(i, h) <= r32); a[i] = ok ? a[i] : NEG; }
+                S[c] = a;
             }
+            u32x4 v4[5][4];
+#pragma unroll
+            for (int c = 0; c < 5; ++c) { int j = q0 - 64 + 32 * c + (lane >> 1); j = j < 0 ? 0 : (j >= n ? n - 1 : j);
+                const u32x4* vp = (const u32x4*)(zb + (size_t)(j * d + r) * ZW + 2048 + hg * 64 + (lane & 1) * 32);
+#pragma unroll
+                for (int i = 0; i < 4; ++i) v4[c][i] = vp[i]; }
             float mx = NEG;
 #pragma unroll
             for (int c = 0; c < 5; ++c)
@@ -450,25 +531,17 @@
             const unsigned trbase = (unsigned)(size_t)vst + (4 * h + ((lane & 15) >> 2)) * AT_VPITCH + 32 * ((lane >> 4) & 1) + 8 * (lane & 3);
 #pragma unroll
             for (int c = 0; c < 5; ++c) {
-                const int j0 = q0 - 64 + 32 * c;
-                if (j0 >= 0 && j0 < n) {
-                    const int vtok = (j0 + (lane >> 1)) * d + r;
-                    const u32x4* vp = (const u32x4*)(zb + (size_t)vtok * ZW + 2048 + hg * 64 + (lane & 1) * 32);
-                    u32x4 v4[4];
-#pragma unroll
-                    for (int i = 0; i < 4; ++i) v4[i] = vp[i];
-                    LAS u32x4* vw = (LAS u32x4*)(vst + (lane >> 1) * AT_VPITCH + (lane & 1) * 64);
-#pragma unroll
-                    for (int i = 0; i < 4; ++i) vw[i] = v4[i];
-                    asm volatile("s_waitcnt lgkmcnt(0)" ::: "memory");
-#pragma unroll
-                    for (int s = 0; s < 2; ++s) {
-                        const bf16x8 pf = pack_step(S[c], s);
-                        s16x4 lo0, hi0, lo1, hi1;
-                        tr_read4(trbase + 16 * s * AT_VPITCH, lo0, hi0, lo1, hi1);
-                        const bf16x8 va0 = __builtin_shufflevector(lo0, hi0, 0, 1, 2, 3, 4, 5, 6, 7), va1 = __builtin_shufflevector(lo1, hi1, 0, 1, 2, 3, 4, 5, 6, 7);
-                        O0 = MFMA32(va0, pf, O0); O1 = MFMA32(va1, pf, O1);
-                    }
+                LAS u32x4* vw = (LAS u32x4*)(vst + (lane >> 1) * AT_VPITCH + (lane & 1) * 64);
+#pragma unroll
+                for (int i = 0; i < 4; ++i) vw[i] = v4[c][i];
+                asm volatile("s_waitcnt lgkmcnt(0)" ::: "memory");
+#pragma unroll
+                for (int s = 0; s < 2; ++s) {
+                    const bf16x8 pf = pack_step(S[c], s);
+                    s16x4 lo0, hi0, lo1, hi1;
+                    tr_read4(trbase + 16 * s * AT_VPITCH, lo0, hi0, lo1, hi1);
+                    const bf16x8 va0 = __builtin_shufflevector(lo0, hi0, 0, 1, 2, 3, 4, 5, 6, 7), va1 = __builtin_shufflevector(lo1, hi1, 0, 1, 2, 3, 4, 5, 6, 7);
+                    O0 = MFMA32(va0, pf, O0); O1 = MFMA32(va1, pf, O1);
                 }
             }
             const float inv = 1.0f / den, lse = mx + __logf(den);
@@ -501,8 +574,11 @@
 
 __device__ __forceinline__ void pool_unit(LAS unsigned char* lds, const bf16* Z, bf16* POOLED, int b, int t0, int wid, int lane, int tid) {
     const bf16* zb = Z + (size_t)b * SEQ * ZW;
-    for (int rr = wid; rr < 80; rr += NWAVES) { const int t = t0 - 8 + rr;
-        if (t >= 0 && t < SEQ) *(LAS u32x4*)(lds + rr * 1024 + lane * 16) = *(const u32x4*)(zb + (size_t)t * ZW + lane * 8); }
+    { u32x4 rv[10];
+#pragma unroll
+      for (int k = 0; k < 10; ++k) { int t = t0 - 8 + wid + 8 * k; t = t < 0 ? 0 : (t >= SEQ ? SEQ - 1 : t); rv[k] = *(const u32x4*)(zb + (size_t)t * ZW + lane * 8); }
+#pragma unroll
+      for (int k = 0; k < 10; ++k) *(LAS u32x4*)(lds + (wid + 8 * k) * 1024 + lane * 16) = rv[k]; }
     __syncthreads();
 #pragma unroll 1
     for (int k = 0; k < 8; ++k) { const int idx = tid + 512 * k, tl = idx >> 6, cu = idx & 63, t = t0 + tl, hw = 1 << (cu >> 4);
@@ -526,37 +602,43 @@
     const int tid = threadIdx.x, lane = tid & 63, wid = __builtin_amdgcn_readfirstlane(tid >> 6);
     const int G = gridDim.x, bx = blockIdx.x;
     const int vcu = (G % 8 == 0) ? (bx % 8) * (G / 8) + bx / 8 : bx;
-    unsigned char* ws = args.ws;
-    bf16* W1T = (bf16*)(ws + WS_W1T); bf16* WPT = (bf16*)(ws + WS_WPT); bf16* WUAT = (bf16*)(ws + WS_WUAT); bf16* WOT = (bf16*)(ws + WS_WOT);
-    bf16* WGUT = (bf16*)(ws + WS_WGUT); bf16* WDT = (bf16*)(ws + WS_WDT);
-    float* ROPE = (float*)(ws + WS_ROPE); float* SSQ2 = (float*)(ws + WS_SSQ2);
-    bf16* XB = (bf16*)(ws + WS_XB); bf16* POOLED = (bf16*)(ws + WS_POOLED); bf16* MERGED = (bf16*)(ws + WS_MERGED);
-    bf16* Z = (bf16*)(ws + WS_Z); bf16* MB = Z; bf16* ACT = Z;
-    float* OUT = args.out; bf16* GB = (bf16*)args.out;
+    const __attribute__((address_space(4))) unsigned char* ka = (const __attribute__((address_space(4))) unsigned char*)__builtin_amdgcn_kernarg_segment_ptr();
+    typedef const float* cfp_t; typedef unsigned char* ucp_t;
+#define ARG_IN(i) (*(volatile cfp_t __attribute__((address_space(4)))*)(ka + 8 * (i)))
+#define ARG_OUT() ((float*)*(volatile cfp_t __attribute__((address_space(4)))*)(ka + 128))
+#define ARG_WS() (*(volatile ucp_t __attribute__((address_space(4)))*)(ka + 136))
+#define WSP(off) ((bf16*)(ws + (off)))
     const int lo = args.ph_lo, hi = args.ph_hi;
 #ifndef PH_MASK
 #define PH_MASK 255
 #endif
 #define IN(k) (((PH_MASK >> (k)) & 1) && lo <= (k) && (k) < hi)
 #define SEAM(k) do { if (IN(k) && IN((k) + 1)) grid.sync(); } while (0)
-
-    if (IN(0)) {
+#ifndef PROBE_DUP
+#define PROBE_DUP -1
+#endif
+#define REPS(k) for (int rep_ = 0; rep_ < ((PROBE_DUP == (k)) ? 2 : 1); ++rep_)
+
+    REPS(0) if (IN(0)) { if (rep_) grid.sync();
+        unsigned char* ws = ARG_WS();
+        bf16* W1T = WSP(WS_W1T); bf16* WPT = WSP(WS_WPT); bf16* WUAT = WSP(WS_WUAT); bf16* WOT = WSP(WS_WOT); bf16* WGUT = WSP(WS_WGUT); bf16* WDT = WSP(WS_WDT);
+        float* ROPE = (float*)(ws + WS_ROPE); bf16* XB = WSP(WS_XB);
         LAS float* scr = (LAS float*)(lds + wid * 16384);
         const int gw = vcu * NWAVES + wid, NGW = G * NWAVES;
         constexpr int I_IN = (DM / 64) * (ZW / 32), I_G = (DM / 64) * (GW / 32), I_UA = (256 / 64) * (DM / 32), I_O = (DM / 64) * (DM / 32), I_F = (DM / 64) * (FF / 32), I_D = (FF / 64) * (DM / 32);
         constexpr int NITEMS = I_IN + I_G + I_UA + I_O + 2 * I_F + I_D;
         for (int it = gw; it < NITEMS; it += NGW) {
             int r = it;
-            if (r < I_IN) { p0_transpose_item(args.in[3], DM, ZW, W1T, 0, 0, args.in[2], scr, r, lane); continue; } r -= I_IN;
-            if (r < I_G) { p0_transpose_item(args.in[8], DM, GW, W1T, 0, ZW, args.in[2], scr, r, lane); continue; } r -= I_G;
-            if (r < I_UA) { p0_transpose_item(args.in[7], 256, DM, WUAT, 0, 0, nullptr, scr, r, lane); continue; } r -= I_UA;
-            if (r < I_O) { p0_transpose_item(args.in[10], DM, DM, WOT, 0, 0, nullptr, scr, r, lane); continue; } r -= I_O;
-            if (r < I_F) { p0_transpose_item(args.in[12], DM, FF, WGUT, 1, 0, args.in[11], scr, r, lane); continue; } r -= I_F;
-            if (r < I_F) { p0_transpose_item(args.in[13], DM, FF, WGUT, 1, 128, args.in[11], scr, r, lane); continue; } r -= I_F;
-            p0_transpose_item(args.in[14], FF, DM, WDT, 0, 0, nullptr, scr, r, lane);
+            if (r < I_IN) { p0_transpose_item(ARG_IN(3), DM, ZW, W1T, 0, 0, ARG_IN(2), scr, r, lane); continue; } r -= I_IN;
+            if (r < I_G) { p0_transpose_item(ARG_IN(8), DM, GW, W1T, 0, ZW, ARG_IN(2), scr, r, lane); continue; } r -= I_G;
+            if (r < I_UA) { p0_transpose_item(ARG_IN(7), 256, DM, WUAT, 0, 0, nullptr, scr, r, lane); continue; } r -= I_UA;
+            if (r < I_O) { p0_transpose_item(ARG_IN(10), DM, DM, WOT, 0, 0, nullptr, scr, r, lane); continue; } r -= I_O;
+            if (r < I_F) { p0_transpose_item(ARG_IN(12), DM, FF, WGUT, 1, 0, ARG_IN(11), scr, r, lane); continue; } r -= I_F;
+            if (r < I_F) { p0_transpose_item(ARG_IN(13), DM, FF, WGUT, 1, 128, ARG_IN(11), scr, r, lane); continue; } r -= I_F;
+            p0_transpose_item(ARG_IN(14), FF, DM, WDT, 0, 0, nullptr, scr, r, lane);
         }
         for (int it = vcu; it < 128; it += G) { const int g = it >> 5, cb = (it >> 1) & 15, n = (it & 1) * 512 + tid;
-            const float* maps = args.in[4] + (size_t)(g * 128 + cb * 8) * 128; const float* sc = args.in[5] + g * 128; const float* wu = args.in[6] + (size_t)g * 128 * DM + n;
+            const float* maps = ARG_IN(4) + (size_t)(g * 128 + cb * 8) * 128; const float* sc = ARG_IN(5) + g * 128; const float* wu = ARG_IN(6) + (size_t)g * 128 * DM + n;
             float a[8];
 #pragma unroll
             for (int ci = 0; ci < 8; ++ci) a[ci] = 0.f;
@@ -565,71 +647,72 @@
                 for (int ci = 0; ci < 8; ++ci) a[ci] += maps[ci * 128 + dd] * w; }
             u32x4 o; o.x = pk2(a[0], a[1]); o.y = pk2(a[2], a[3]); o.z = pk2(a[4], a[5]); o.w = pk2(a[6], a[7]);
             *(u32x4*)(WPT + (size_t)n * 512 + g * 128 + cb * 8) = o; }
+        for (int i = vcu * 512 + tid; i < 384 * 64; i += G * 512) ((unsigned*)(ws + WS_CNT))[i] = 0u;
         for (int i = vcu * 512 + tid; i < SEQ * 8; i += G * 512) { const int pos = i >> 3, f = i & 7;
             const float invf = exp2f(-(float)f * (18.931568569324174f / 8.0f));
             const double rev = (double)pos * (double)invf * 0.15915494309189535; const float fr_ = (float)(rev - __builtin_rint(rev));
             const float sn = __builtin_amdgcn_sinf(fr_), cs = __builtin_amdgcn_cosf(fr_);
             ROPE[pos * 16 + f] = cs; ROPE[pos * 16 + 8 + f] = sn; }
-        for (int m = gw; m < T; m += NGW) {
-            const float* xrow = (m < 32 * SEQ) ? args.in[0] + (size_t)m * DM : args.in[1] + (size_t)(m - 32 * SEQ) * DM;
-            const f32x4* xr = (const f32x4*)xrow + lane; f32x4 v[4]; float s = 0.f;
-#pragma unroll
-            for (int j = 0; j < 4; ++j) { v[j] = xr[64 * j]; s += (v[j].x * v[j].x + v[j].y * v[j].y) + (v[j].z * v[j].z + v[j].w * v[j].w); }
-            const float rstd = 1.0f / sqrtf(wave_sum(s) * (1.0f / DM) + EPS);
-            u32x2* o8 = (u32x2*)(XB + (size_t)m * DM) + lane;
-#pragma unroll
-            for (int j = 0; j < 4; ++j) { u32x2 w; w.x = pk2(v[j].x * rstd, v[j].y * rstd); w.y = pk2(v[j].z * rstd, v[j].w * rstd); o8[64 * j] = w; }
+        for (int m0 = gw * 4; m0 < T; m0 += NGW * 4) {
+            f32x4 v[4][4];
+#pragma unroll
+            for (int rr = 0; rr < 4; ++rr) { const int m = m0 + rr;
+                const float* xrow = (m < 32 * SEQ) ? ARG_IN(0) + (size_t)m * DM : ARG_IN(1) + (size_t)(m - 32 * SEQ) * DM;
+                const f32x4* xr = (const f32x4*)xrow + lane;
+#pragma unroll
+                for (int j = 0; j < 4; ++j) v[rr][j] = xr[64 * j]; }
+#pragma unroll
+            for (int rr = 0; rr < 4; ++rr) { float s = 0.f;
+#pragma unroll
+                for (int j = 0; j < 4; ++j) s += (v[rr][j].x * v[rr][j].x + v[rr][j].y * v[rr][j].y) + (v[rr][j].z * v[rr][j].z + v[rr][j].w * v[rr][j].w);
+                const float rstd = 1.0f / sqrtf(wave_sum(s) * (1.0f / DM) + EPS);
+                u32x2* o8 = (u32x2*)(XB + (size_t)(m0 + rr) * DM) + lane;
+#pragma unroll
+                for (int j = 0; j < 4; ++j) { u32x2 w; w.x = pk2(v[rr][j].x * rstd, v[rr][j].y * rstd); w.y = pk2(v[rr][j].z * rstd, v[rr][j].w * rstd); o8[64 * j] = w; } }
         }
         __syncthreads();
     }
     SEAM(0);
-    if (IN(1)) {
-        pg8::Gemm g{XB, W1T, T, N1, DM}; pg8::StaticOrder S; S.init(T, N1, G, bx);
-        ep::EpiZG E{Z, GB, args.in[9], ROPE};
+    REPS(1) if (IN(1)) { if (rep_) grid.sync();
+        unsigned char* ws = ARG_WS();
+        pg8::Gemm g{WSP(WS_XB), WSP(WS_W1T), T, N1, DM}; pg8::StaticOrder S; S.init(T, N1, G, bx);
+        ep::EpiZG E{WSP(WS_Z), (bf16*)ARG_OUT(), ARG_IN(9), (const float*)(ws + WS_ROPE)};
         pg8::gemm_phase<ep::EpiZG, pg8::StaticOrder, true, true>(lds, g, S, E);
     }
     SEAM(1);
-    if (IN(2)) {
+    REPS(2) if (IN(2)) { if (rep_) grid.sync();
+        unsigned char* ws = ARG_WS(); const bf16* Z = WSP(WS_Z); bf16* MERGED = WSP(WS_MERGED); bf16* POOLED = WSP(WS_POOLED);
         for (int u = vcu; u < NB * 16; u += G) attn_unit(lds, Z, MERGED, u >> 4, (u >> 2) & 3, u & 3, wid, lane, tid);
         for (int u = vcu; u < NB * 32; u += G) pool_unit(lds, Z, POOLED, u >> 5, (u & 31) * 64, wid, lane, tid);
     }
     SEAM(2);
-    if (IN(3)) {
-        { pg8::Gemm g{POOLED, WPT, T, DM, 512}; pg8::StaticOrder S; S.init(T, DM, G, bx); ep::EpiGate<0> E{MB, GB};
+    REPS(3) if (IN(3)) { if (rep_) grid.sync();
+        unsigned char* ws = ARG_WS(); bf16* MB = WSP(WS_Z); const bf16* GB = (const bf16*)ARG_OUT();
+        { pg8::Gemm g{WSP(WS_POOLED), WSP(WS_WPT), T, DM, 512}; pg8::StaticOrder S; S.init(T, DM, G, bx); ep::EpiGate<0> E{MB, GB};
           pg8::gemm_phase<ep::EpiGate<0>, pg8::StaticOrder, true, true>(lds, g, S, E); }
-        { pg8::Gemm g{MERGED, WUAT, T, DM, 256}; pg8::StaticOrder S; S.init(T, DM, G, bx); ep::EpiGate<1> E{MB, GB};
+        { pg8::Gemm g{WSP(WS_MERGED), WSP(WS_WUAT), T, DM, 256}; pg8::StaticOrder S; S.init(T, DM, G, bx); ep::EpiGate<1> E{MB, GB};
           pg8::gemm_phase<ep::EpiGate<1>, pg8::StaticOrder, true, true>(lds, g, S, E); }
     }
     SEAM(3);
-    if (IN(4)) {
-        pg8::Gemm g{MB, WOT, T, DM, DM}; pg8::StaticOrder S; S.init(T, DM, G, bx);
-        ep::EpiRes<1> E{args.in[0], args.in[1] - (size_t)32 * SEQ * DM, OUT, XB, SSQ2};
+    REPS(4) if (IN(4)) { if (rep_) grid.sync();
+        unsigned char* ws = ARG_WS();
+        pg8::Gemm g{WSP(WS_Z), WSP(WS_WOT), T, DM, DM}; pg8::StaticOrder S; S.init(T, DM, G, bx);
+        ep::EpiRes<1> E{ARG_IN(0), ARG_IN(1) - (size_t)32 * SEQ * DM, ARG_OUT(), WSP(WS_XB), (float*)(ws + WS_SSQ2), (LAS float*)(lds + RING_BYTES)};
         pg8::gemm_phase<ep::EpiRes<1>, pg8::StaticOrder, true, true>(lds, g, S, E);
     }
     SEAM(4);
-    if (IN(5)) {
-        pg8::Gemm g{XB, WGUT, T, 2 * FF, DM}; pg8::StaticOrder S; S.init(T, 2 * FF, G, bx);
-        ep::EpiSwiGLU E{ACT, SSQ2};
+    REPS(5) if (IN(5)) { if (rep_) grid.sync();
+        unsigned char* ws = ARG_WS();
+        pg8::Gemm g{WSP(WS_XB), WSP(WS_WGUT), T, 2 * FF, DM}; pg8::StaticOrder S; S.init(T, 2 * FF, G, bx);
+        ep::EpiSwiGLU E{WSP(WS_Z), (const float*)(ws + WS_SSQ2)};
         pg8::gemm_phase<ep::EpiSwiGLU, pg8::StaticOrder, true, true>(lds, g, S, E);
     }
     SEAM(5);
     if (IN(6)) {
-        pg8::Gemm g{ACT, WDT, T, DM, FF}; pg8::StaticOrder S; S.init(T, DM, G, bx);
-        ep::EpiRes<0> E{OUT, OUT, OUT, nullptr, nullptr};
-        pg8::gemm_phase<ep::EpiRes<0>, pg8::StaticOrder, true, true>(lds, g, S, E);
-    }
-    SEAM(6);
-    if (IN(7)) {
-        const int gw = vcu * NWAVES + wid, NGW = G * NWAVES;
-        const f32x4* gp = (const f32x4*)args.in[15] + lane; f32x4 gn[4];
-#pragma unroll
-        for (int j = 0; j < 4; ++j) gn[j] = gp[64 * j];
-        for (int m = gw; m < T; m += NGW) { f32x4* xr = (f32x4*)(OUT + (size_t)m * DM) + lane; f32x4 v[4]; float s = 0.f;
-#pragma unroll
-            for (int j = 0; j < 4; ++j) { v[j] = xr[64 * j]; s += (v[j].x * v[j].x + v[j].y * v[j].y) + (v[j].z * v[j].z + v[j].w * v[j].w); }
-            const float rstd = 1.0f / sqrtf(wave_sum(s) * (1.0f / DM) + EPS);
-#pragma unroll
-            for (int j = 0; j < 4; ++j) xr[64 * j] = v[j] * rstd * gn[j]; }
+        unsigned char* ws = ARG_WS();
+        pg8::Gemm g{WSP(WS_Z), WSP(WS_WDT), T, DM, FF}; pg8::StaticOrder S; S.init(T, DM, G, bx);
+        ep::EpiFinal E{ARG_OUT(), ARG_IN(15), (unsigned*)(ws + WS_SLOTS), (unsigned*)(ws + WS_CNT), (LAS float*)(lds + RING_BYTES)};
+        pg8::gemm_phase<ep::EpiFinal, pg8::StaticOrder, true, true>(lds, g, S, E);
     }
 #undef IN
 #undef SEAM
@@ -653,11 +736,11 @@
     for (int i = 0; i < 16; ++i) a.in[i] = (const float*)d_in[i];
     a.out = (float*)d_out; a.ws = (unsigned char*)d_ws;
 #if MK_ONE_LAUNCH
-    a.ph_lo = 0; a.ph_hi = 8;
+    a.ph_lo = 0; a.ph_hi = 7;
     void* kargs[] = {&a};
     hipError_t e = hipLaunchCooperativeKernel((const void*)mk_fwd, dim3(grid), dim3(NWAVES * 64), kargs, LDS_BYTES, stream);
     if (e != hipSuccess) fprintf(stderr, "cooperative launch failed: %s (grid %d)\n", hipGetErrorString(e), grid);
 #else
-    for (int p = 0; p < 8; ++p) { a.ph_lo = p; a.ph_hi = p + 1; hipLaunchKernelGGL(mk_fwd, dim3(grid), dim3(NWAVES * 64), LDS_BYTES, stream, a); }
+    for (int p = 0; p < 7; ++p) { a.ph_lo = p; a.ph_hi = p + 1; hipLaunchKernelGGL(mk_fwd, dim3(grid), dim3(NWAVES * 64), LDS_BYTES, stream, a); }
 #endif
 }
```

Result: faster. 3.807 ms (-5.9%).
